# Performance work log

Hardware: AMD Instinct MI355X
Metric: run time of the kernel (lower is better)

Reference implementation:

```python
"""One inference step (prompt group + sample group) of a 2-layer hybrid decoder trunk.

Each layer (post-norm, DeepNorm residual scaling):
  z = x @ w_in   (one combined input projection; columns partitioned among the four mixers + branch gates)
  A: RG-LRU branch  (width-4 causal depthwise conv -> real-gated linear recurrence, gated by gelu branch)
  B: Conformer conv (GLU -> causal depthwise conv width 31 -> channel LayerNorm -> swish)
  C: multi-scale trailing mean pooling (windows 2/4/8/16 on 4 channel groups, minus token) -> per-group linear map * per-channel scale
  D: short gated conv  B * conv_w3(C * h)
  each branch projected to D_MODEL, merged by per-channel sigmoid gates, one output projection w_out
  x = LN(alpha*x + mix);  x = LN(alpha*x + SwiGLU(x))

Inputs:
  x_prompt (BATCH, SEQ, D_MODEL)               positions 0..SEQ-1, no past
  x_sample (DEC_BATCH, DEC_SEQ, D_MODEL)       positions PAST_LEN..PAST_LEN+DEC_SEQ-1
  state_rglru_h        (DEPTH, DEC_BATCH, W_MIX)               RG-LRU hidden state
  state_rglru_conv     (DEPTH, DEC_BATCH, RG_CONV-1, W_MIX)    last 3 conv-input rows
  state_conformer_conv (DEPTH, DEC_BATCH, CONF_CONV-1, W_MIX)  last 30 GLU-output rows
  state_pool           (DEPTH, DEC_BATCH, POOL_BUF, W_MIX)     last 15 pooling-input rows
  state_shortconv      (DEPTH, DEC_BATCH, SC_CONV-1, W_MIX)    last 2 rows of C*h
  followed by the weights (leading DEPTH axis).
Output tuple:
  (y_prompt (BATCH,SEQ,D_MODEL), y_sample (DEC_BATCH,DEC_SEQ,D_MODEL),
   prompt_rglru_h (DEPTH,BATCH,W_MIX), prompt_rglru_conv (DEPTH,BATCH,3,W_MIX),
   prompt_conformer_conv (DEPTH,BATCH,30,W_MIX), prompt_pool (DEPTH,BATCH,15,W_MIX),
   prompt_shortconv (DEPTH,BATCH,2,W_MIX),
   sample_rglru_h (DEPTH,DEC_BATCH,W_MIX), sample_rglru_conv (DEPTH,DEC_BATCH,3,W_MIX),
   sample_conformer_conv (DEPTH,DEC_BATCH,30,W_MIX), sample_pool (DEPTH,DEC_BATCH,15,W_MIX),
   sample_shortconv (DEPTH,DEC_BATCH,2,W_MIX))
"""
import jax, jax.numpy as jnp
from jax import lax

D_MODEL = 1024
BATCH = 8
SEQ = 2048
DEPTH = 2
DEC_BATCH = 128
DEC_SEQ = 4
PAST_LEN = 16384

W_MIX = 512
N_BRANCH = 4
RG_BLOCKS = 8
RG_BLOCK = W_MIX // RG_BLOCKS
RG_CONV = 4
RG_C = 8.0
CONF_CONV = 31
POOL_WINDOWS = (2, 4, 8, 16)
POOL_GROUPS = len(POOL_WINDOWS)
POOL_GW = W_MIX // POOL_GROUPS
POOL_BUF = max(POOL_WINDOWS) - 1
SC_CONV = 3
D_FF = -(-8 * D_MODEL // (3 * 256)) * 256
IN_COLS = 8 * W_MIX + N_BRANCH * D_MODEL
ALPHA = (2 * DEPTH) ** 0.25
BETA = (8 * DEPTH) ** -0.25
LN_EPS = 1e-5


def layer_norm(x, g, b):
    xf = x.astype(jnp.float32)
    mu = jnp.mean(xf, axis=-1, keepdims=True)
    var = jnp.mean(jnp.square(xf - mu), axis=-1, keepdims=True)
    y = (xf - mu) * lax.rsqrt(var + LN_EPS) * g.astype(jnp.float32) + b.astype(jnp.float32)
    return y.astype(x.dtype)


def causal_dwconv(buf, x, w):
    """buf (B, K-1, C) preceding rows, x (B, T, C), w (K, C); w[K-1] weighs the current row."""
    xp = jnp.concatenate([buf.astype(x.dtype), x], axis=1)
    y = lax.conv_general_dilated(xp, w[:, None, :].astype(x.dtype), window_strides=(1,), padding="VALID",
                                 dimension_numbers=("NWC", "WIO", "NWC"), feature_group_count=x.shape[-1])
    return y, xp[:, -(w.shape[0] - 1):]


def rg_lru(x, h0, w_a, b_a, w_x, b_x, lam):
    """x (B,T,W_MIX), h0 (B,W_MIX). h_t = a_t h_{t-1} + sqrt(1-a_t^2) (i_t x_t)."""
    bsz, t = x.shape[0], x.shape[1]
    xb = x.reshape(bsz, t, RG_BLOCKS, RG_BLOCK)
    r = jax.nn.sigmoid(jnp.einsum('btnc,ncd->btnd', xb, w_a).reshape(bsz, t, W_MIX) + b_a)
    i = jax.nn.sigmoid(jnp.einsum('btnc,ncd->btnd', xb, w_x).reshape(bsz, t, W_MIX) + b_x)
    log_a = -RG_C * r.astype(jnp.float32) * jax.nn.softplus(-lam.astype(jnp.float32))
    a = jnp.exp(log_a)
    mult = jnp.sqrt(-jnp.expm1(2.0 * log_a))
    b = mult * (i * x).astype(jnp.float32)
    b = b.at[:, 0].add(a[:, 0] * h0.astype(jnp.float32))

    def combine(left, right):
        return (left[0] * right[0], right[0] * left[1] + right[1])

    _, h = lax.associative_scan(combine, (a, b), axis=1)
    return h.astype(x.dtype), h[:, -1].astype(x.dtype)


def pool_mixer(buf, c, start, pool_w, pool_scale):
    """Trailing-window means (cumulative-sum form) minus token, per channel group."""
    bsz, t = c.shape[0], c.shape[1]
    p = jnp.concatenate([buf.astype(c.dtype), c], axis=1).astype(jnp.float32)
    cs = jnp.concatenate([jnp.zeros_like(p[:, :1]), jnp.cumsum(p, axis=1)], axis=1)
    pos = start + jnp.arange(t)
    outs = []
    for g, w in enumerate(POOL_WINDOWS):
        sl = slice(g * POOL_GW, (g + 1) * POOL_GW)
        hi = cs[:, POOL_BUF + 1:POOL_BUF + 1 + t, sl]
        lo = cs[:, POOL_BUF + 1 - w:POOL_BUF + 1 - w + t, sl]
        cnt = jnp.minimum(w, pos + 1).astype(jnp.float32)[None, :, None]
        outs.append((hi - lo) / cnt - p[:, POOL_BUF:, sl])
    m = jnp.concatenate(outs, axis=-1).astype(c.dtype).reshape(bsz, t, POOL_GROUPS, POOL_GW)
    y = jnp.einsum('btgc,gcd->btgd', m, pool_w).reshape(bsz, t, W_MIX) * pool_scale
    return y, p[:, -POOL_BUF:].astype(c.dtype)


def run_layer(x, h0, rg_buf, cf_buf, pool_buf, sc_buf, start,
              w_in, rg_conv_w, rg_conv_b, rg_w_a, rg_b_a, rg_w_x, rg_b_x, rg_lambda,
              cf_conv_w, cf_conv_b, cf_ln_g, cf_ln_b, pool_w, pool_scale, sc_conv_w,
              w_branch, w_out, ln1_g, ln1_b, w_ff_gate, w_ff_up, w_ff_down, ln2_g, ln2_b):
    z = x @ w_in
    a_x, a_gate, b_val, b_gate, c_in, d_b, d_c, d_h, gates = jnp.split(
        z, [W_MIX * k for k in range(1, 9)], axis=-1)
    a_conv, rg_buf_new = causal_dwconv(rg_buf, a_x, rg_conv_w)
    a_h, h_new = rg_lru(a_conv + rg_conv_b, h0, rg_w_a, rg_b_a, rg_w_x, rg_b_x, rg_lambda)
    y_a = a_h * jax.nn.gelu(a_gate)
    glu = b_val * jax.nn.sigmoid(b_gate)
    b_conv, cf_buf_new = causal_dwconv(cf_buf, glu, cf_conv_w)
    y_b = jax.nn.silu(layer_norm(b_conv + cf_conv_b, cf_ln_g, cf_ln_b))
    y_c, pool_buf_new = pool_mixer(pool_buf, c_in, start, pool_w, pool_scale)
    sc_conv, sc_buf_new = causal_dwconv(sc_buf, d_c * d_h, sc_conv_w)
    y_d = d_b * sc_conv
    gate_parts = jnp.split(gates, N_BRANCH, axis=-1)
    branches = (y_a, y_b, y_c, y_d)
    merged = jax.nn.sigmoid(gate_parts[0]) * (branches[0] @ w_branch[0])
    for n in range(1, N_BRANCH):
        merged = merged + jax.nn.sigmoid(gate_parts[n]) * (branches[n] @ w_branch[n])
    x = layer_norm(ALPHA * x + merged @ w_out, ln1_g, ln1_b)
    f = (jax.nn.silu(x @ w_ff_gate) * (x @ w_ff_up)) @ w_ff_down
    x = layer_norm(ALPHA * x + f, ln2_g, ln2_b)
    return x, h_new, rg_buf_new, cf_buf_new, pool_buf_new, sc_buf_new


def setup_inputs(seed: int = 0) -> dict:
    key = jax.random.key(seed)
    ks = iter(jax.random.split(key, 40))
    nrm = lambda shape, s: jax.random.normal(next(ks), shape, jnp.float32) * s
    u = jax.random.uniform(next(ks), (DEPTH, W_MIX), jnp.float32, 0.9, 0.999)
    a_base = u ** (1.0 / RG_C)
    rg_lambda = jnp.log(a_base) - jnp.log1p(-a_base)
    return {
        "x_prompt": nrm((BATCH, SEQ, D_MODEL), 1.0),
        "x_sample": nrm((DEC_BATCH, DEC_SEQ, D_MODEL), 1.0),
        "state_rglru_h": nrm((DEPTH, DEC_BATCH, W_MIX), 0.5),
        "state_rglru_conv": nrm((DEPTH, DEC_BATCH, RG_CONV - 1, W_MIX), 1.0),
        "state_conformer_conv": nrm((DEPTH, DEC_BATCH, CONF_CONV - 1, W_MIX), 0.5),
        "state_pool": nrm((DEPTH, DEC_BATCH, POOL_BUF, W_MIX), 1.0),
        "state_shortconv": nrm((DEPTH, DEC_BATCH, SC_CONV - 1, W_MIX), 1.0),
        "w_in": nrm((DEPTH, D_MODEL, IN_COLS), D_MODEL ** -0.5),
        "rg_conv_w": nrm((DEPTH, RG_CONV, W_MIX), RG_CONV ** -0.5),
        "rg_conv_b": nrm((DEPTH, W_MIX), 0.01),
        "rg_w_a": nrm((DEPTH, RG_BLOCKS, RG_BLOCK, RG_BLOCK), RG_BLOCK ** -0.5),
        "rg_b_a": nrm((DEPTH, W_MIX), 0.01),
        "rg_w_x": nrm((DEPTH, RG_BLOCKS, RG_BLOCK, RG_BLOCK), RG_BLOCK ** -0.5),
        "rg_b_x": nrm((DEPTH, W_MIX), 0.01),
        "rg_lambda": rg_lambda,
        "cf_conv_w": nrm((DEPTH, CONF_CONV, W_MIX), CONF_CONV ** -0.5),
        "cf_conv_b": nrm((DEPTH, W_MIX), 0.01),
        "cf_ln_g": 1.0 + nrm((DEPTH, W_MIX), 0.02),
        "cf_ln_b": nrm((DEPTH, W_MIX), 0.02),
        "pool_w": nrm((DEPTH, POOL_GROUPS, POOL_GW, POOL_GW), POOL_GW ** -0.5),
        "pool_scale": 1.0 + nrm((DEPTH, W_MIX), 0.1),
        "sc_conv_w": nrm((DEPTH, SC_CONV, W_MIX), SC_CONV ** -0.5),
        "w_branch": nrm((DEPTH, N_BRANCH, W_MIX, D_MODEL), BETA * W_MIX ** -0.5),
        "w_out": nrm((DEPTH, D_MODEL, D_MODEL), BETA * D_MODEL ** -0.5),
        "ln1_g": 1.0 + nrm((DEPTH, D_MODEL), 0.02),
        "ln1_b": nrm((DEPTH, D_MODEL), 0.02),
        "w_ff_gate": nrm((DEPTH, D_MODEL, D_FF), D_MODEL ** -0.5),
        "w_ff_up": nrm((DEPTH, D_MODEL, D_FF), D_MODEL ** -0.5),
        "w_ff_down": nrm((DEPTH, D_FF, D_MODEL), BETA * D_FF ** -0.5),
        "ln2_g": 1.0 + nrm((DEPTH, D_MODEL), 0.02),
        "ln2_b": nrm((DEPTH, D_MODEL), 0.02),
    }


def reference(x_prompt, x_sample, state_rglru_h, state_rglru_conv, state_conformer_conv, state_pool,
              state_shortconv, w_in, rg_conv_w, rg_conv_b, rg_w_a, rg_b_a, rg_w_x, rg_b_x, rg_lambda,
              cf_conv_w, cf_conv_b, cf_ln_g, cf_ln_b, pool_w, pool_scale, sc_conv_w, w_branch, w_out,
              ln1_g, ln1_b, w_ff_gate, w_ff_up, w_ff_down, ln2_g, ln2_b):
    weights = (w_in, rg_conv_w, rg_conv_b, rg_w_a, rg_b_a, rg_w_x, rg_b_x, rg_lambda,
               cf_conv_w, cf_conv_b, cf_ln_g, cf_ln_b, pool_w, pool_scale, sc_conv_w,
               w_branch, w_out, ln1_g, ln1_b, w_ff_gate, w_ff_up, w_ff_down, ln2_g, ln2_b)
    bp = x_prompt.shape[0]
    dt = x_prompt.dtype
    yp, ys = x_prompt, x_sample
    p_new = [[] for _ in range(5)]
    s_new = [[] for _ in range(5)]
    for l in range(DEPTH):
        wl = [w[l] for w in weights]
        zero_states = (jnp.zeros((bp, W_MIX), dt),
                       jnp.zeros((bp, RG_CONV - 1, W_MIX), dt),
                       jnp.zeros((bp, CONF_CONV - 1, W_MIX), dt),
                       jnp.zeros((bp, POOL_BUF, W_MIX), dt),
                       jnp.zeros((bp, SC_CONV - 1, W_MIX), dt))
        outp = run_layer(yp, *zero_states, 0, *wl)
        outs = run_layer(ys, state_rglru_h[l], state_rglru_conv[l], state_conformer_conv[l],
                         state_pool[l], state_shortconv[l], PAST_LEN, *wl)
        yp, ys = outp[0], outs[0]
        for k in range(5):
            p_new[k].append(outp[k + 1])
            s_new[k].append(outs[k + 1])
    p_h, p_rgc, p_cf, p_pool, p_sc = [jnp.stack(v, axis=0) for v in p_new]
    s_h, s_rgc, s_cf, s_pool, s_sc = [jnp.stack(v, axis=0) for v in s_new]
    return (yp, ys, p_h, p_rgc, p_cf, p_pool, p_sc, s_h, s_rgc, s_cf, s_pool, s_sc)
```

## Files before the change

### kernel.hip

```cpp
#include <hip/hip_runtime.h>
#include <cstdio>
#include <cstdint>

#ifndef PROBE_REP
#define PROBE_REP 0
#endif
#define NREP(k) (1 + ((PROBE_REP >> (k)) & 1))
#ifndef PROBE2
#define PROBE2 0
#endif
#define NREP2(j) (1 + ((PROBE2 >> (j)) & 1))
#ifndef MK_SPLIT
#define MK_SPLIT 0
#endif

constexpr int DM = 1024, WMIX = 512, NPB = 8, SEQ = 2048, NSB = 128, DSEQ = 4;
constexpr int MP = NPB * SEQ, MS = NSB * DSEQ, M = MP + MS;
constexpr int FF = 2816, INC = 8192, ZC = 3072, YC = 2048, GC = 4096;
constexpr float LN_EPS = 1e-5f, ALPHA = 1.41421356237f;
constexpr size_t O_Y = 0, O_PH = (size_t)M * DM, O_PRGC = O_PH + 8192, O_PCF = O_PRGC + 24576, O_PPOOL = O_PCF + 245760, O_PSC = O_PPOOL + 122880,
                 O_SH = O_PSC + 16384, O_SRGC = O_SH + 131072, O_SCF = O_SRGC + 393216, O_SPOOL = O_SCF + 3932160, O_SSC = O_SPOOL + 1966080, O_END = O_SSC + 262144;
static_assert(O_END == 24403968, "output map");

__device__ __forceinline__ int opqv(int v) { asm volatile("" : "+v"(v)); return v; }
__device__ __forceinline__ int lane_now() { int l; asm volatile("v_mbcnt_lo_u32_b32 %0, -1, 0\n\tv_mbcnt_hi_u32_b32 %0, -1, %0" : "=v"(l)); return l; }
__device__ __forceinline__ int opqs(int v) { asm volatile("" : "+s"(v)); return v; }
namespace pg8 {
#define PG8_LAS __attribute__((address_space(3)))
typedef unsigned short bf16_t;
typedef short bf16x8 __attribute__((ext_vector_type(8)));
typedef float f32x4 __attribute__((ext_vector_type(4)));
typedef float f32x2 __attribute__((ext_vector_type(2)));
typedef unsigned u32x4 __attribute__((ext_vector_type(4)));
typedef unsigned u32x2 __attribute__((ext_vector_type(2)));
typedef _Float16 f16x4 __attribute__((ext_vector_type(4)));
typedef _Float16 f16x8 __attribute__((ext_vector_type(8)));
constexpr int BM = 256, BK = 64, HALF = 128, HTB = HALF * BK * 2, STAGE_BYTES = 8 * HTB, NXCD = 8, WGM = 8;

__host__ __device__ __forceinline__ int lds_byte(int r, int c) { const int st = (r >> 4) * 2 + (c >> 5), rr = r & 15, cc = c & 31, ob = rr * 64 + cc * 2; return st * 1024 + (ob ^ (((ob >> 9) & 1) << 5)); }
__host__ __device__ __forceinline__ void stage_rc(int b, int& R, int& C) { const int st = b / 1024, sb = b % 1024, swz = sb ^ (((sb >> 9) & 1) << 5); R = (st >> 1) * 16 + swz / 64; C = (st & 1) * 32 + (swz % 64) / 2; }
__host__ __device__ __forceinline__ int perm32(int rho) { const int n = rho >> 4, i = rho & 15; return 8 * (i >> 2) + 4 * n + (i & 3); }

struct Unit { int pm, pn, nt, mode, aux; long offA, offB; };
struct Gemm { const bf16_t* A; const bf16_t* Bt; int lda, ldb; const bf16_t* As; };

enum { SK_PLAIN = 0, SK_P3 = 1, SK_P4 = 2, SK_P6 = 3 };
struct UnitOrder {
    int kind, nN, nwgP, nS, ntP, G, c; long offA_s; const unsigned* ready = nullptr; unsigned need = 0; unsigned* doneP = nullptr; unsigned* doneS = nullptr; bool remap = false;
    __device__ __forceinline__ void init(int kind_, int N_, int K_, int G_, int c_, long offA_s_, bool prompt = true, bool sample = true) { kind = kind_; nN = N_ / BM; nwgP = prompt ? 64 * nN : 0; ntP = K_ / BK; G = G_; c = c_; offA_s = offA_s_;
        nS = !sample ? 0 : kind_ == SK_PLAIN ? 2 * nN : kind_ == SK_P3 ? 32 : kind_ == SK_P4 ? 128 : 88; }
    __device__ __forceinline__ bool next(int i, Unit& u, const Gemm& g) const {
        const long L = (long)i * G + c; const long ra = (long)BM * g.lda * 2, rb = (long)BM * g.ldb * 2;
        if (L < nwgP) {
            int wgid = (int)L; { const int q = nwgP / NXCD, xcd = wgid % NXCD, off = wgid / NXCD; wgid = xcd * q + off; }
            const int nig = WGM * nN; u.pm = (wgid / nig) * WGM + ((wgid % nig) % WGM); u.pn = (wgid % nig) / WGM;
            u.nt = ntP; u.mode = 0; u.aux = 0; u.offA = u.pm * ra; u.offB = u.pn * rb; return true; }
        int s = (int)(L - nwgP);
        if (remap) { const int r = c & 63, h = c >> 6; if (i != 1) return false;
            if (kind == SK_P3) { if (r >= 8) return false; s = h * 8 + r; } else { if (r < 8 || r >= 40) return false; s = h * 32 + r - 8; } }
        if (s >= nS) return false;
        if (kind == SK_PLAIN) { u.pm = 64 + (s & 1); u.pn = s >> 1; u.nt = ntP; u.mode = 0; u.aux = 0; u.offA = u.pm * ra; u.offB = u.pn * rb; }
        else if (kind == SK_P3) { const int n = s & 3, tile = s >> 2; u.pm = 64 + (tile & 1); u.pn = tile >> 1; u.nt = 8; u.mode = 1; u.aux = n; u.offA = u.pm * ra + 1024 * n; u.offB = u.pn * rb + 1024 * n; }
        else if (kind == SK_P4) { const int ch = s & 15, tile = s >> 4, n = ch >> 2, kin = (ch & 3) * 256; u.pm = 64 + (tile & 1); u.pn = tile >> 1; u.nt = 4; u.mode = 1; u.aux = ch;
            u.offA = ((long)(n * 512 + (u.pm - 64) * 256) * 1024 + kin) * 2; u.offB = u.pn * rb + kin * 2; }
        else { const int ch = s % 11, tile = s / 11; u.pm = 64 + (tile & 1); u.pn = tile >> 1; u.nt = 4; u.mode = 1; u.aux = ch; u.offA = u.pm * ra + 512 * ch; u.offB = u.pn * rb + 512 * ch; }
        return true;
    }
    __device__ __forceinline__ void a_ready(const Unit& u, int wid) const {
        if (ready == nullptr || u.pm < 64) return;
        if (wid == 0) { unsigned spins = 0;
            while ((unsigned)__builtin_amdgcn_readfirstlane(__hip_atomic_load(ready, __ATOMIC_RELAXED, __HIP_MEMORY_SCOPE_AGENT)) < need) { __builtin_amdgcn_s_sleep(2); if (++spins > (1u << 20)) break; }
            __builtin_amdgcn_fence(__ATOMIC_ACQUIRE, "agent");
            asm volatile("s_waitcnt vmcnt(0)" ::: "memory"); }
        asm volatile("" ::: "memory"); __builtin_amdgcn_s_barrier(); asm volatile("" ::: "memory");
    }
    __device__ __forceinline__ void unit_done(const Unit& u, int wid) const {
        if (doneP == nullptr) return;
        asm volatile("s_waitcnt vmcnt(0)" ::: "memory"); __builtin_amdgcn_s_barrier(); asm volatile("" ::: "memory");
        if (wid == 0) { if (lane_now() == 0) { __builtin_amdgcn_fence(__ATOMIC_RELEASE, "agent"); asm volatile("s_waitcnt vmcnt(0)" ::: "memory");
            __hip_atomic_fetch_add(u.pm < 64 ? doneP : doneS, 1u, __ATOMIC_RELAXED, __HIP_MEMORY_SCOPE_AGENT); } }
    }
};

__device__ __forceinline__ unsigned cvt_pk_bf16(float lo, float hi) { unsigned r; asm volatile("v_cvt_pk_bf16_f32 %0, %1, %2" : "=v"(r) : "v"(lo), "v"(hi)); return r; }
__device__ __forceinline__ float sigmoidf_fast(float x) { return __builtin_amdgcn_rcpf(1.0f + __builtin_amdgcn_exp2f(-1.44269504089f * x)); }
__device__ __forceinline__ float gelu_tanh(float x) { const float t = x * x, y = x * fmaf(t, -0.10294324f, -2.3022082f); return x * __builtin_amdgcn_rcpf(1.0f + __builtin_amdgcn_exp2f(y)); }

__device__ __forceinline__ void acc_zero(f32x4 (&acc)[2][2][4][2]) {
#pragma unroll
    for (int a = 0; a < 2; ++a)
#pragma unroll
        for (int b = 0; b < 2; ++b)
#pragma unroll
            for (int m = 0; m < 4; ++m)
#pragma unroll
                for (int n = 0; n < 2; ++n) acc[a][b][m][n] = (f32x4){0.f, 0.f, 0.f, 0.f};
}
__device__ __forceinline__ float* state_ptr(float* out, int R, int keep, int layer, size_t p_off, size_t s_off) {
    if (R < MP) { const int b = R >> 11, j = (R & 2047) - (2048 - keep); return j < 0 ? nullptr : out + p_off + (size_t)((layer * 8 + b) * keep + j) * 512; }
    const int s = (R - MP) >> 2, j = (R & 3) + keep - 4; return j < 0 ? nullptr : out + s_off + (size_t)((layer * 128 + s) * keep + j) * 512;
}

struct EpiMix {
    static constexpr bool PERM = true, MIDK = false;
    __device__ __forceinline__ void init(f32x4 (&acc)[2][2][4][2], const Unit&, int, int) const { acc_zero(acc); }
    bf16_t* Z; float* out; int layer;
    __device__ __forceinline__ void midk(f32x4 (&)[2][2][4][2], const Unit&, int, int, int, int, int) const {}
    __device__ __forceinline__ void operator()(f32x4 (&acc)[2][2][4][2], const Unit& u, int wr, int wc, int fr_, int fq_) const {
        const int lane_ = lane_now(), fr = lane_ & 15, fq = lane_ >> 4; (void)fr_; (void)fq_;
        const int pn = u.pn; int type, zcol, keep = 0, scol = 0; size_t poff = 0, soff = 0;
        if (pn < 2) { type = 0; zcol = 256 * pn; keep = 3; scol = zcol; poff = O_PRGC; soff = O_SRGC; }
        else if (pn < 4) { type = 1; zcol = 512 + 256 * (pn - 2); }
        else if (pn < 8) { type = 2; zcol = 1024 + 128 * (pn - 4); keep = 30; scol = 128 * (pn - 4); poff = O_PCF; soff = O_SCF; }
        else if (pn < 10) { type = 0; zcol = 1536 + 256 * (pn - 8); keep = 15; scol = 256 * (pn - 8); poff = O_PPOOL; soff = O_SPOOL; }
        else if (pn < 12) { type = 0; zcol = 2048 + 256 * (pn - 10); }
        else { type = 3; zcol = 2560 + 128 * (pn - 12); keep = 2; scol = 128 * (pn - 12); poff = O_PSC; soff = O_SSC; }
        const bool tail = keep != 0 && (u.pm >= 64 || (u.pm & 7) == 7);
        const int row0 = u.pm * BM + wr * 64 + fr, cl = wc * 32 + 8 * fq;
        if (type < 2) {
#pragma unroll
            for (int ai = 0; ai < 2; ++ai)
#pragma unroll
                for (int m = 0; m < 4; ++m) { const int R = row0 + ai * HALF + m * 16; bf16_t* rowp = Z + (size_t)R * ZC + zcol + cl;
                    float* sp = tail ? state_ptr(out, R, keep, layer, poff, soff) : nullptr;
#pragma unroll
                    for (int bj = 0; bj < 2; ++bj) { f32x4 v0 = acc[ai][bj][m][0], v1 = acc[ai][bj][m][1];
                        if (type == 1) { v0 = (f32x4){gelu_tanh(v0[0]), gelu_tanh(v0[1]), gelu_tanh(v0[2]), gelu_tanh(v0[3])}; v1 = (f32x4){gelu_tanh(v1[0]), gelu_tanh(v1[1]), gelu_tanh(v1[2]), gelu_tanh(v1[3])}; }
                        u32x4 w; w.x = cvt_pk_bf16(v0[0], v0[1]); w.y = cvt_pk_bf16(v0[2], v0[3]); w.z = cvt_pk_bf16(v1[0], v1[1]); w.w = cvt_pk_bf16(v1[2], v1[3]);
                        *(u32x4*)(rowp + bj * HALF) = w;
                        if (sp) { *(f32x4*)(sp + scol + cl + bj * HALF) = v0; *(f32x4*)(sp + scol + cl + bj * HALF + 4) = v1; } } }
        } else {
#pragma unroll
            for (int ai = 0; ai < 2; ++ai)
#pragma unroll
                for (int m = 0; m < 4; ++m) { const int R = row0 + ai * HALF + m * 16; bf16_t* rowp = Z + (size_t)R * ZC + zcol + cl;
                    float* sp = tail ? state_ptr(out, R, keep, layer, poff, soff) : nullptr;
                    f32x4 v0, v1; const f32x4 a0 = acc[ai][0][m][0], a1 = acc[ai][0][m][1], b0 = acc[ai][1][m][0], b1 = acc[ai][1][m][1];
                    if (type == 2) {
#pragma unroll
                        for (int i = 0; i < 4; ++i) { v0[i] = a0[i] * sigmoidf_fast(b0[i]); v1[i] = a1[i] * sigmoidf_fast(b1[i]); }
                    } else { v0 = a0 * b0; v1 = a1 * b1; }
                    u32x4 w; w.x = cvt_pk_bf16(v0[0], v0[1]); w.y = cvt_pk_bf16(v0[2], v0[3]); w.z = cvt_pk_bf16(v1[0], v1[1]); w.w = cvt_pk_bf16(v1[2], v1[3]);
                    *(u32x4*)rowp = w;
                    if (sp) { *(f32x4*)(sp + scol + cl) = v0; *(f32x4*)(sp + scol + cl + 4) = v1; } }
        }
    }
};

struct EpiGate {
    static constexpr bool PERM = true, MIDK = false;
    __device__ __forceinline__ void init(f32x4 (&acc)[2][2][4][2], const Unit&, int, int) const { acc_zero(acc); }
    _Float16* G;
    __device__ __forceinline__ void midk(f32x4 (&)[2][2][4][2], const Unit&, int, int, int, int, int) const {}
    __device__ __forceinline__ void operator()(f32x4 (&acc)[2][2][4][2], const Unit& u, int wr, int wc, int fr_, int fq_) const {
        const int lane_ = lane_now(), fr = lane_ & 15, fq = lane_ >> 4; (void)fr_; (void)fq_;
        const int row0 = u.pm * BM + wr * 64 + fr, ch0 = 64 * u.pn + 16 * wc + 4 * fq; const bool plain = u.pm >= 64;
#pragma unroll
        for (int ai = 0; ai < 2; ++ai)
#pragma unroll
            for (int m = 0; m < 4; ++m) { const int R = row0 + ai * HALF + m * 16; _Float16* gp = G + (size_t)R * GC + ch0;
                f16x4 r0, r1, r2, g3;
#pragma unroll
                for (int i = 0; i < 4; ++i) {
                    const float d0 = 1.f + __builtin_amdgcn_exp2f(__builtin_amdgcn_fmed3f(acc[ai][0][m][0][i], -15.f, 15.f)), d1 = 1.f + __builtin_amdgcn_exp2f(__builtin_amdgcn_fmed3f(acc[ai][0][m][1][i], -15.f, 15.f));
                    const float d2 = 1.f + __builtin_amdgcn_exp2f(__builtin_amdgcn_fmed3f(acc[ai][1][m][0][i], -15.f, 15.f)), d3 = 1.f + __builtin_amdgcn_exp2f(__builtin_amdgcn_fmed3f(acc[ai][1][m][1][i], -15.f, 15.f));
                    const float i0 = __builtin_amdgcn_rcpf(d0), i1 = __builtin_amdgcn_rcpf(d1), i2 = __builtin_amdgcn_rcpf(d2), i3 = __builtin_amdgcn_rcpf(d3);
                    if (plain) { r0[i] = (_Float16)i0; r1[i] = (_Float16)i1; r2[i] = (_Float16)i2; }
                    else { r0[i] = (_Float16)(d1 * i0); r1[i] = (_Float16)(d2 * i1); r2[i] = (_Float16)(d3 * i2); }
                    g3[i] = (_Float16)i3; }
                *(f16x4*)(gp) = r0; *(f16x4*)(gp + 1024) = r1; *(f16x4*)(gp + 2048) = r2; *(f16x4*)(gp + 3072) = g3; }
    }
};

struct EpiMerge {
    static constexpr bool PERM = true, MIDK = true;
    __device__ __forceinline__ void init(f32x4 (&acc)[2][2][4][2], const Unit&, int, int) const { acc_zero(acc); }
    const _Float16* G; bf16_t* O; bf16_t* Os;
    __device__ __forceinline__ void scale(f32x4 (&acc)[2][2][4][2], const Unit& u, int seg, int wr, int wc) const {
        const int lane_ = lane_now(), fr = lane_ & 15, fq = lane_ >> 4;
        const int row0 = u.pm * BM + wr * 64 + fr, c0 = 1024 * seg + 256 * u.pn + wc * 32 + 8 * fq;
#pragma unroll
        for (int ai = 0; ai < 2; ++ai)
#pragma unroll
            for (int m = 0; m < 4; ++m) { const _Float16* gp = G + (size_t)(row0 + ai * HALF + m * 16) * GC + c0;
#pragma unroll
                for (int bj = 0; bj < 2; ++bj) { const f16x8 f = *(const f16x8*)(gp + bj * HALF);
                    acc[ai][bj][m][0] *= (f32x4){(float)f[0], (float)f[1], (float)f[2], (float)f[3]}; acc[ai][bj][m][1] *= (f32x4){(float)f[4], (float)f[5], (float)f[6], (float)f[7]}; } }
    }
    __device__ __forceinline__ void midk(f32x4 (&acc)[2][2][4][2], const Unit& u, int seg, int wr, int wc, int, int) const { scale(acc, u, seg, wr, wc); }
    __device__ __forceinline__ void operator()(f32x4 (&acc)[2][2][4][2], const Unit& u, int wr, int wc, int, int) const {
        scale(acc, u, u.mode ? u.aux : 3, wr, wc);
        const int lane_ = lane_now(), fr = lane_ & 15, fq = lane_ >> 4;
        const int row0 = (u.mode ? (u.pm - 64) * BM + 512 * u.aux : u.pm * BM) + wr * 64 + fr, c0 = 256 * u.pn + wc * 32 + 8 * fq;
        bf16_t* O = u.mode ? Os : this->O;
#pragma unroll
        for (int ai = 0; ai < 2; ++ai)
#pragma unroll
            for (int m = 0; m < 4; ++m) { bf16_t* rowp = O + (size_t)(row0 + ai * HALF + m * 16) * DM + c0;
#pragma unroll
                for (int bj = 0; bj < 2; ++bj) { const f32x4 v0 = acc[ai][bj][m][0], v1 = acc[ai][bj][m][1];
                    u32x4 w; w.x = cvt_pk_bf16(v0[0], v0[1]); w.y = cvt_pk_bf16(v0[2], v0[3]); w.z = cvt_pk_bf16(v1[0], v1[1]); w.w = cvt_pk_bf16(v1[2], v1[3]); *(u32x4*)(rowp + bj * HALF) = w; } }
    }
};

struct PanelStats {
    unsigned* xbuf;
    unsigned* cnt;
    __device__ __forceinline__ void run(const f32x4 (&v)[2][2][4][2], const Unit& u, int wr, int wc, PG8_LAS unsigned char* lds, int wid) const {
        const int lane = lane_now(), fr = lane & 15, fq = lane >> 4;
        PG8_LAS f32x2* P = (PG8_LAS f32x2*)lds;
        PG8_LAS f32x2* S = (PG8_LAS f32x2*)(lds + 8192);
#pragma unroll
        for (int ai = 0; ai < 2; ++ai)
#pragma unroll
            for (int m = 0; m < 4; ++m) {
                float s = 0.f;
#pragma unroll
                for (int bj = 0; bj < 2; ++bj)
#pragma unroll
                    for (int n = 0; n < 2; ++n) { const f32x4 x = v[ai][bj][m][n]; s += (x[0] + x[1]) + (x[2] + x[3]); }
                s += __builtin_bit_cast(float, __builtin_amdgcn_ds_bpermute((lane ^ 16) << 2, __builtin_bit_cast(int, s))); s += __builtin_bit_cast(float, __builtin_amdgcn_ds_bpermute((lane ^ 32) << 2, __builtin_bit_cast(int, s)));
                const float mw = s * (1.0f / 64.0f); float q = 0.f;
#pragma unroll
                for (int bj = 0; bj < 2; ++bj)
#pragma unroll
                    for (int n = 0; n < 2; ++n) { const f32x4 d = v[ai][bj][m][n] - mw; q += (d[0] * d[0] + d[1] * d[1]) + (d[2] * d[2] + d[3] * d[3]); }
                q += __builtin_bit_cast(float, __builtin_amdgcn_ds_bpermute((lane ^ 16) << 2, __builtin_bit_cast(int, q))); q += __builtin_bit_cast(float, __builtin_amdgcn_ds_bpermute((lane ^ 32) << 2, __builtin_bit_cast(int, q)));
                if (fq == 0) P[(ai * HALF + wr * 64 + m * 16 + fr) * 4 + wc] = (f32x2){mw, q};
            }
        asm volatile("s_waitcnt lgkmcnt(0)" ::: "memory"); __builtin_amdgcn_s_barrier(); asm volatile("" ::: "memory");
        const int row = wid * 32 + (lane & 31);
        if (lane < 32) {
            const f32x2 a = P[row * 4 + 0], b = P[row * 4 + 1], c = P[row * 4 + 2], d = P[row * 4 + 3];
            const float mt = (a.x + b.x + c.x + d.x) * 0.25f;
            const float da = a.x - mt, db = b.x - mt, dc = c.x - mt, dd = d.x - mt;
            const float m2 = (a.y + b.y) + (c.y + d.y) + 64.0f * ((da * da + db * db) + (dc * dc + dd * dd));
            unsigned long long* slot = (unsigned long long*)xbuf + ((size_t)(u.pm * BM + row) * 4 + u.pn);
            __hip_atomic_store(slot, ((unsigned long long)__float_as_uint(m2) << 32) | __float_as_uint(mt), __ATOMIC_RELAXED, __HIP_MEMORY_SCOPE_AGENT);
        }
        asm volatile("s_waitcnt vmcnt(0)" ::: "memory");
        if (lane == 0) __hip_atomic_fetch_add(cnt + 64 * u.pm, 1u, __ATOMIC_RELAXED, __HIP_MEMORY_SCOPE_AGENT);
        if (wid == 0) {
            unsigned spins = 0;
            while ((unsigned)__builtin_amdgcn_readfirstlane(__hip_atomic_load(cnt + 64 * u.pm, __ATOMIC_RELAXED, __HIP_MEMORY_SCOPE_AGENT)) < 32u) { __builtin_amdgcn_s_sleep(2); if (++spins > (1u << 20)) break; }
            __builtin_amdgcn_fence(__ATOMIC_ACQUIRE, "agent");
        }
        asm volatile("s_waitcnt vmcnt(0) lgkmcnt(0)" ::: "memory"); __builtin_amdgcn_s_barrier(); asm volatile("" ::: "memory");
        if (lane < 32) {
            const unsigned long long* slot = (const unsigned long long*)xbuf + (size_t)(u.pm * BM + row) * 4; float mt[4], m2[4]; float ms = 0.f;
#pragma unroll
            for (int t = 0; t < 4; ++t) { const unsigned long long w = __hip_atomic_load(slot + t, __ATOMIC_RELAXED, __HIP_MEMORY_SCOPE_AGENT); mt[t] = __uint_as_float((unsigned)w); m2[t] = __uint_as_float((unsigned)(w >> 32)); ms += mt[t]; }
            const float mean = ms * 0.25f; float q = 0.f;
#pragma unroll
            for (int t = 0; t < 4; ++t) { const float dm = mt[t] - mean; q += m2[t] + 256.0f * dm * dm; }
            S[row] = (f32x2){mean, __builtin_amdgcn_rsqf(q * (1.0f / 1024.0f) + LN_EPS)};
        }
        asm volatile("s_waitcnt lgkmcnt(0)" ::: "memory"); __builtin_amdgcn_s_barrier(); asm volatile("" ::: "memory");
    }
};
struct EpiRes {
    static constexpr bool PERM = false, MIDK = false;
    __device__ __forceinline__ void init(f32x4 (&acc)[2][2][4][2], const Unit& u, int wr, int wc) const {
        if (u.mode) { acc_zero(acc); return; }
        const int lane_ = lane_now(), fr = lane_ & 15, fq = lane_ >> 4;
        const size_t e0 = (size_t)(u.pm * BM + wr * 64 + fr) * DM + 256 * u.pn + wc * 32 + 4 * fq;
        if (base16) {
#pragma unroll
            for (int ai = 0; ai < 2; ++ai)
#pragma unroll
                for (int m = 0; m < 4; ++m)
#pragma unroll
                    for (int bj = 0; bj < 2; ++bj)
#pragma unroll
                        for (int n = 0; n < 2; ++n) { const u32x2 w = *(const u32x2*)(base16 + e0 + (size_t)(ai * HALF + m * 16) * DM + bj * HALF + n * 16);
                            acc[ai][bj][m][n] = (f32x4){__uint_as_float(w.x << 16), __uint_as_float(w.x & 0xffff0000u), __uint_as_float(w.y << 16), __uint_as_float(w.y & 0xffff0000u)} * ALPHA; }
            return; }
#pragma unroll
        for (int ai = 0; ai < 2; ++ai)
#pragma unroll
            for (int m = 0; m < 4; ++m)
#pragma unroll
                for (int bj = 0; bj < 2; ++bj)
#pragma unroll
                    for (int n = 0; n < 2; ++n) acc[ai][bj][m][n] = *(const f32x4*)(baseP + e0 + (size_t)(ai * HALF + m * 16) * DM + bj * HALF + n * 16) * ALPHA;
    }
    const float* baseP; const bf16_t* base16; float* out; bf16_t* xb; const float* lng; const float* lnb; float* slab; PanelStats st; PG8_LAS unsigned char* xlds; int wid;
    __device__ __forceinline__ void midk(f32x4 (&)[2][2][4][2], const Unit&, int, int, int, int, int) const {}
    __device__ __forceinline__ void operator()(f32x4 (&acc)[2][2][4][2], const Unit& u, int wr, int wc, int fr_, int fq_) const {
        const int lane_ = lane_now(), fr = lane_ & 15, fq = lane_ >> 4; (void)fr_; (void)fq_;
        const int row0 = u.pm * BM + wr * 64 + fr, c0 = 256 * u.pn + wc * 32 + 4 * fq;
        if (u.mode) {
#pragma unroll
            for (int ai = 0; ai < 2; ++ai)
#pragma unroll
                for (int m = 0; m < 4; ++m) { float* op = slab + ((size_t)u.aux * 512 + (row0 - MP) + ai * HALF + m * 16) * DM + c0;
#pragma unroll
                    for (int bj = 0; bj < 2; ++bj)
#pragma unroll
                        for (int n = 0; n < 2; ++n) *(f32x4*)(op + bj * HALF + n * 16) = acc[ai][bj][m][n]; }
            return; }
        st.run(acc, u, wr, wc, xlds, wid);
        const PG8_LAS f32x2* S = (const PG8_LAS f32x2*)(xlds + 8192);
#pragma unroll
        for (int bj = 0; bj < 2; ++bj)
#pragma unroll
            for (int n = 0; n < 2; ++n) { const int cc = c0 + bj * HALF + n * 16; const f32x4 gv = *(const f32x4*)(lng + cc), bv = *(const f32x4*)(lnb + cc);
#pragma unroll
                for (int ai = 0; ai < 2; ++ai)
#pragma unroll
                    for (int m = 0; m < 4; ++m) { const int r = ai * HALF + wr * 64 + m * 16 + fr; const f32x2 sr = S[r]; const size_t off = (size_t)(u.pm * BM + r) * DM + cc;
                        const f32x4 o = (acc[ai][bj][m][n] - sr.x) * sr.y * gv + bv; if (out) *(f32x4*)(out + off) = o;
                        if (xb) { u32x2 w; w.x = cvt_pk_bf16(o[0], o[1]); w.y = cvt_pk_bf16(o[2], o[3]); *(u32x2*)(xb + off) = w; }
                        if (m & 1) asm volatile("" ::: "memory"); } }
    }
};

struct EpiSwi {
    static constexpr bool PERM = true, MIDK = false;
    __device__ __forceinline__ void init(f32x4 (&acc)[2][2][4][2], const Unit&, int, int) const { acc_zero(acc); }
    bf16_t* H;
    __device__ __forceinline__ void midk(f32x4 (&)[2][2][4][2], const Unit&, int, int, int, int, int) const {}
    __device__ __forceinline__ void operator()(f32x4 (&acc)[2][2][4][2], const Unit& u, int wr, int wc, int fr_, int fq_) const {
        const int lane_ = lane_now(), fr = lane_ & 15, fq = lane_ >> 4; (void)fr_; (void)fq_;
        const int row0 = u.pm * BM + wr * 64 + fr, c0 = 128 * u.pn + wc * 32 + 8 * fq;
#pragma unroll
        for (int ai = 0; ai < 2; ++ai)
#pragma unroll
            for (int m = 0; m < 4; ++m) { bf16_t* rowp = H + (size_t)(row0 + ai * HALF + m * 16) * FF + c0;
                const f32x4 g0 = acc[ai][0][m][0], g1 = acc[ai][0][m][1], u0 = acc[ai][1][m][0], u1 = acc[ai][1][m][1]; f32x4 v0, v1;
#pragma unroll
                for (int i = 0; i < 4; ++i) { v0[i] = g0[i] * sigmoidf_fast(g0[i]) * u0[i]; v1[i] = g1[i] * sigmoidf_fast(g1[i]) * u1[i]; }
                u32x4 w; w.x = cvt_pk_bf16(v0[0], v0[1]); w.y = cvt_pk_bf16(v0[2], v0[3]); w.z = cvt_pk_bf16(v1[0], v1[1]); w.w = cvt_pk_bf16(v1[2], v1[3]);
                *(u32x4*)rowp = w; }
    }
};

template <class Epi, class Sched, bool ALIGN_EPI>
__device__ __forceinline__ void gemm_phase(PG8_LAS unsigned char* lds, const Gemm g, const Sched& S, const Epi& E, int wave_id) {
    const int wid = opqs(wave_id), lane = lane_now(), tid = wid * 64 + lane, wr = wid >> 2, wc = wid & 3, fr = lane & 15, fq = lane >> 4;
    unsigned voffA[2], voffB[2];
#pragma unroll
    for (int i = 0; i < 2; ++i) { int R, C; stage_rc(tid * 16 + i * 8192, R, C); const int Rb = Epi::PERM ? ((R & ~31) + perm32(R & 31)) : R;
        voffA[i] = (unsigned)(R * g.lda + C) * 2u; voffB[i] = (unsigned)(Rb * g.ldb + C) * 2u; }
    const size_t kstep = (size_t)(BK * 2);
    const size_t hstepA = (size_t)HALF * g.lda * 2, hstepB = (size_t)HALF * g.ldb * 2;
    const unsigned ldsw = (unsigned)wid * 1024u;
    const int aoff = lds_byte(wr * 64 + fr, fq * 8), boff = lds_byte(wc * 32 + fr, fq * 8);
#define PG8_SA(b, h) (((b) * 2 + (h)) * HTB)
#define PG8_SB(b, h) ((4 + (b) * 2 + (h)) * HTB)
#define PG8_STAGE(bufoff, gbase, voff) do { _Pragma("unroll") for (int _i = 0; _i < 2; ++_i) \
        __builtin_amdgcn_global_load_lds((const unsigned*)((const char*)(gbase) + (voff)[_i]), (PG8_LAS unsigned*)(lds + (bufoff) + ldsw + _i * 8192), 16, 0, 0); } while (0)
#define PG8_LDA(dst, b, h) do { _Pragma("unroll") for (int m = 0; m < 4; ++m) _Pragma("unroll") for (int k = 0; k < 2; ++k) dst[m][k] = *(const PG8_LAS bf16x8*)(lds + PG8_SA(b, h) + aoff + m * 2048 + k * 1024); } while (0)
#define PG8_LDB(dst, b, h) do { _Pragma("unroll") for (int n = 0; n < 2; ++n) _Pragma("unroll") for (int k = 0; k < 2; ++k) dst[n][k] = *(const PG8_LAS bf16x8*)(lds + PG8_SB(b, h) + boff + n * 2048 + k * 1024); } while (0)
#define PG8_MMA(ai, bj, At, Bt) do { __builtin_amdgcn_s_setprio(1); _Pragma("unroll") for (int m = 0; m < 4; ++m) _Pragma("unroll") for (int n = 0; n < 2; ++n) _Pragma("unroll") for (int k = 0; k < 2; ++k) \
        acc[ai][bj][m][n] = __builtin_amdgcn_mfma_f32_16x16x32_bf16(Bt[n][k], At[m][k], acc[ai][bj][m][n], 0, 0, 0); __builtin_amdgcn_s_setprio(0); } while (0)
#define PG8_WAIT_V(n) asm volatile("s_waitcnt vmcnt(" #n ")" ::: "memory")
#define PG8_WAIT_L(n) asm volatile("s_waitcnt lgkmcnt(" #n ")" ::: "memory")
#define PG8_BAR __builtin_amdgcn_s_barrier()
#define PG8_SCHED __builtin_amdgcn_sched_barrier(0)
    Unit cur, nxt; int ui = 0;
    if (!S.next(0, cur, g)) return;
    f32x4 acc[2][2][4][2];
    E.init(acc, cur, wr, wc);
    bf16x8 At[4][2], B0[2][2], B1[2][2];
    const char* cA = (const char*)(cur.mode ? g.As : g.A) + cur.offA; const char* cB = (const char*)g.Bt + cur.offB;
    PG8_STAGE(PG8_SB(0, 0), cB, voffB); PG8_STAGE(PG8_SB(0, 1), cB + hstepB, voffB); PG8_STAGE(PG8_SA(0, 0), cA, voffA); PG8_STAGE(PG8_SA(0, 1), cA + hstepA, voffA);
    if (wr == 1) PG8_BAR;
    PG8_WAIT_V(2); PG8_BAR;
    PG8_STAGE(PG8_SB(1, 0), cB + kstep, voffB); PG8_STAGE(PG8_SA(1, 0), cA + kstep, voffA); PG8_STAGE(PG8_SB(1, 1), cB + hstepB + kstep, voffB);
    PG8_WAIT_V(6); PG8_BAR;
    for (;;) {
        const bool has_next = S.next(ui + 1, nxt, g);
        const char* nA = has_next ? (const char*)(nxt.mode ? g.As : g.A) + nxt.offA : cA; const char* nB = has_next ? (const char*)g.Bt + nxt.offB : cB;
        const int nt = cur.nt, TSEG = Epi::MIDK ? 8 : nt;
        for (int t0 = 0; t0 < nt; t0 += TSEG) {
        if constexpr (Epi::MIDK) { if (t0 != 0) { PG8_SCHED; E.midk(acc, cur, t0 / TSEG - 1, wr, wc, 0, 0); PG8_SCHED; } }
#pragma unroll 1
        for (int t = t0; t < t0 + TSEG; t += 2) {
            const bool last = (t == nt - 2);
            if (last && has_next) S.a_ready(nxt, wid);
            const char* a1 = cA + (size_t)(t + 1) * kstep;
            const char* a2 = last ? nA : cA + (size_t)(t + 2) * kstep; const char* b2 = last ? nB : cB + (size_t)(t + 2) * kstep;
            const char* a3 = a2 + kstep; const char* b3 = b2 + kstep;
            PG8_LDB(B0, 0, 0); PG8_LDB(B1, 0, 1); PG8_SCHED; PG8_LDA(At, 0, 0); PG8_STAGE(PG8_SA(1, 1), a1 + hstepA, voffA);
            PG8_WAIT_V(8); PG8_WAIT_L(0); PG8_BAR; PG8_MMA(0, 0, At, B0); PG8_MMA(0, 1, At, B1); PG8_BAR; PG8_SCHED;
            PG8_LDA(At, 0, 1); PG8_STAGE(PG8_SB(0, 0), b2, voffB); PG8_STAGE(PG8_SB(0, 1), b2 + hstepB, voffB); PG8_STAGE(PG8_SA(0, 0), a2, voffA);
            PG8_WAIT_V(8); PG8_WAIT_L(0); PG8_BAR; PG8_MMA(1, 0, At, B0); PG8_MMA(1, 1, At, B1); PG8_BAR; PG8_SCHED;
            PG8_LDB(B0, 1, 0); PG8_LDB(B1, 1, 1); PG8_SCHED; PG8_LDA(At, 1, 0); PG8_STAGE(PG8_SA(0, 1), a2 + hstepA, voffA);
            PG8_WAIT_V(8); PG8_WAIT_L(0); PG8_BAR; PG8_MMA(0, 0, At, B0); PG8_MMA(0, 1, At, B1); PG8_BAR; PG8_SCHED;
            PG8_LDA(At, 1, 1); PG8_STAGE(PG8_SB(1, 0), b3, voffB); PG8_STAGE(PG8_SB(1, 1), b3 + hstepB, voffB); PG8_STAGE(PG8_SA(1, 0), a3, voffA);
            PG8_WAIT_V(8); PG8_WAIT_L(0); PG8_BAR; PG8_MMA(1, 0, At, B0); PG8_MMA(1, 1, At, B1); PG8_BAR; PG8_SCHED;
        }
        }
        if constexpr (ALIGN_EPI) { if (wr == 0) PG8_BAR; }
        E(acc, cur, wr, wc, 0, 0);
        S.unit_done(cur, wid);
        if (!has_next) break;
        cur = nxt; cA = nA; cB = nB; ++ui;
        E.init(acc, cur, wr, wc);
        if constexpr (ALIGN_EPI) { if (wr == 1) PG8_BAR; }
    }
    PG8_WAIT_V(0);
    if constexpr (!ALIGN_EPI) { if (wr == 0) PG8_BAR; }
    PG8_BAR;
#undef PG8_SA
#undef PG8_SB
#undef PG8_STAGE
#undef PG8_LDA
#undef PG8_LDB
#undef PG8_MMA
#undef PG8_WAIT_V
#undef PG8_WAIT_L
#undef PG8_BAR
#undef PG8_SCHED
}
}

constexpr int NWAVES = 8;
constexpr int NPHASE = 19;
constexpr size_t MiB = 1u << 20;
constexpr size_t WS_CTL = 0, CTL_ZERO_BYTES = 1 * MiB;
constexpr size_t WS_WA = 1 * MiB;
constexpr size_t WS_XB = 18 * MiB;
constexpr size_t WS_Y = 51 * MiB;
constexpr size_t WS_ZG = 117 * MiB;
constexpr size_t WS_BT3 = 249 * MiB, WS_BT4 = 253 * MiB, WS_BT5 = WS_WA, WS_BT6 = WS_ZG + 108 * MiB;
constexpr size_t WS_MB4S = WS_WA + 13 * MiB;
constexpr size_t WS_SLAB = WS_Y;
constexpr size_t WS_END = 255 * MiB;
static_assert(WS_XB + (size_t)M * DM * 2 <= WS_Y && WS_Y + (size_t)M * YC * 2 <= WS_ZG && WS_ZG + (size_t)M * GC * 2 <= WS_BT3 && WS_SLAB + (size_t)16 * 512 * DM * 4 <= WS_Y + 40 * MiB && WS_Y + 40 * MiB + 4 * 512 * 1024 <= WS_ZG, "ws map");
static_assert((size_t)M * FF * 2 <= 108 * MiB && WS_BT5 + (size_t)2 * FF * DM * 2 <= WS_MB4S && WS_MB4S + 4 * MiB <= WS_XB && WS_BT6 + (size_t)DM * FF * 2 <= WS_BT3, "ws map 2");
constexpr int CW_DN = 12288 + 64 * 8;
constexpr int CW_P0 = 65536;
constexpr int CW_RDY = 12288;
constexpr int CW_TMO = 0, CW_CODE = 1, CW_BAR = 4096, CW_SEAM = 16384, SEAM_BANK = 8192;
constexpr size_t WS_XCH = WS_Y + 40 * MiB;
constexpr int XLDS_OFF = 131072 + 1024;
constexpr int RING_OFF = 0, RING_BYTES = 131072;
constexpr int LDSCTL_OFF = RING_BYTES, MISC_OFF = LDSCTL_OFF + 320;
constexpr int LDS_BYTES = 147456;

#define GAS __attribute__((address_space(1)))
#define LAS __attribute__((address_space(3)))
typedef unsigned short bf16;
typedef unsigned v4u __attribute__((ext_vector_type(4)));
typedef unsigned v2u __attribute__((ext_vector_type(2)));
typedef float f32x4 __attribute__((ext_vector_type(4)));
typedef float f32x2 __attribute__((ext_vector_type(2)));
typedef short bf16x8 __attribute__((ext_vector_type(8)));
typedef GAS unsigned gu32;
#define RLX_AGENT __ATOMIC_RELAXED, __HIP_MEMORY_SCOPE_AGENT
#define LDS_WAIT() asm volatile("s_waitcnt lgkmcnt(0)" ::: "memory")
#define VM_WAIT() asm volatile("s_waitcnt vmcnt(0)" ::: "memory")
__device__ __forceinline__ unsigned pk2(float lo, float hi) { return pg8::cvt_pk_bf16(lo, hi); }
__device__ __forceinline__ float bflo(unsigned v) { return __uint_as_float(v << 16); }
__device__ __forceinline__ float bfhi(unsigned v) { return __uint_as_float(v & 0xffff0000u); }
__device__ __forceinline__ float bf1(unsigned short h) { return __uint_as_float((unsigned)h << 16); }
__device__ __forceinline__ unsigned short f2bf(float f) { return (unsigned short)(pg8::cvt_pk_bf16(f, 0.f) & 0xffffu); }

#define XB_TMO      128
#define XB_XCNT(j)  (256  + 64 * (j))
#define XB_XSUB(j)  (1280 + 64 * (j))
#define XB_XGEN(j)  (2304 + 64 * (j))
#define XB_TOP      3328
#define XB_TOPGEN   3392
#define XCD_BAR_WORDS 3456
#define XB_SPIN_CAP (1u << 18)
__device__ __forceinline__ unsigned xb_ld(unsigned* p)              { return __hip_atomic_load(p, __ATOMIC_RELAXED, __HIP_MEMORY_SCOPE_AGENT); }
__device__ __forceinline__ unsigned xb_add(unsigned* p, unsigned v) { return __hip_atomic_fetch_add(p, v, __ATOMIC_RELAXED, __HIP_MEMORY_SCOPE_AGENT); }
__device__ __forceinline__ unsigned xb_xcc_id() { return (unsigned)__builtin_amdgcn_s_getreg((3 << 11) | 20) & 0xFu; }
#define XB_SPIN(cond, bar) do { unsigned _sp = 0; while (cond) { __builtin_amdgcn_s_sleep(1); \
    if ((++_sp & 255u) == 0u) { if (xb_ld(&(bar)[XB_TMO])) break; if (_sp > XB_SPIN_CAP) { atomicAdd(&(bar)[XB_TMO], 1u); break; } } } } while (0)
struct XcdBarrier { unsigned* bar; unsigned x; volatile LAS unsigned* st; };
__device__ __forceinline__ XcdBarrier xcd_barrier_post(unsigned* bar, volatile LAS unsigned* st) {
    XcdBarrier b; b.bar = bar; b.x = xb_xcc_id(); b.st = st;
    if (threadIdx.x == 0) (void)xb_add(&bar[XB_XCNT(b.x)], 1u);
    return b;
}
__device__ __forceinline__ void xcd_barrier_complete(unsigned* bar, unsigned x, unsigned& nloc, unsigned& nx) {
    const unsigned G = gridDim.x * gridDim.y * gridDim.z;
    unsigned sum, cnt, mine, sp = 0u;
    for (;;) {
        sum = 0u; cnt = 0u; mine = 0u;
#pragma unroll
        for (unsigned j = 0; j < 16; ++j) { const unsigned c = xb_ld(&bar[XB_XCNT(j)]); sum += c; cnt += (c > 0u) ? 1u : 0u; mine = (j == x) ? c : mine; }
        if (sum == G) break;
        __builtin_amdgcn_s_sleep(1);
        if ((++sp & 255u) == 0u) { if (xb_ld(&bar[XB_TMO])) break; if (sp > XB_SPIN_CAP) { atomicAdd(&bar[XB_TMO], 1u); break; } }
    }
    nloc = mine > 0u ? mine : 1u; nx = cnt > 0u ? cnt : 1u;
}
__device__ __forceinline__ void xcd_barrier(const XcdBarrier& b) {
    asm volatile("s_waitcnt vmcnt(0)" ::: "memory");
    __syncthreads();
    if (threadIdx.x == 0) {
        unsigned* bar = b.bar;
        __builtin_amdgcn_s_waitcnt(0);
        unsigned nloc = b.st[0], nx = b.st[1];
        if (nloc == 0u) { xcd_barrier_complete(bar, b.x, nloc, nx); b.st[0] = nloc; b.st[1] = nx; }
        const unsigned old = xb_add(&bar[XB_XSUB(b.x)], 1u);
        const unsigned gen = old / nloc;
        if (old + 1u == (gen + 1u) * nloc) {
            __builtin_amdgcn_fence(__ATOMIC_RELEASE, "agent");
            asm volatile("s_waitcnt vmcnt(0)" ::: "memory");
            const unsigned og = xb_add(&bar[XB_TOP], 1u);
            const unsigned tg = og / nx;
            if (og + 1u == (tg + 1u) * nx) xb_add(&bar[XB_TOPGEN], 1u);
            else XB_SPIN(xb_ld(&bar[XB_TOPGEN]) == tg, bar);
            __builtin_amdgcn_fence(__ATOMIC_ACQUIRE, "agent");
            xb_add(&bar[XB_XGEN(b.x)], 1u);
            asm volatile("s_waitcnt vmcnt(0)" ::: "memory");
        } else {
            XB_SPIN(xb_ld(&bar[XB_XGEN(b.x)]) == gen, bar);
            __builtin_amdgcn_fence(__ATOMIC_ACQUIRE, "agent");
            asm volatile("s_waitcnt vmcnt(0)" ::: "memory");
        }
    }
    __syncthreads();
}

struct Frame {
    LAS unsigned char* lds;
    volatile LAS unsigned* MISC;
    gu32* ctl;
    int tid, lane, wave, G, bid;
    const float* const* in;
    float* out;
    unsigned char* ws;
};
enum { I_XP = 0, I_XS, I_SH, I_SRGC, I_SCF, I_SPOOL, I_SSC, I_WIN, I_RGCW, I_RGCB, I_RGWA, I_RGBA, I_RGWX, I_RGBX, I_LAM, I_CFW, I_CFB, I_CFG, I_CFBB, I_POOLW, I_POOLS, I_SCW,
       I_WBR, I_WOUT, I_LN1G, I_LN1B, I_WG, I_WU, I_WD, I_LN2G, I_LN2B };

__device__ __forceinline__ float shfl_idx(float v, int src_lane) { return __builtin_bit_cast(float, __builtin_amdgcn_ds_bpermute(src_lane << 2, __builtin_bit_cast(int, v))); }
__device__ __forceinline__ float wave_sum(float v, int lane) {
#pragma unroll
    for (int o = 1; o < 64; o <<= 1) v += shfl_idx(v, lane ^ o);
    return v;
}

enum { RM_ID = 0, RM_WIN = 1, RM_GU = 2 };
template <int MODE> __device__ __forceinline__ int rowmap(int s, int extra) {
    if (MODE == RM_ID) return s;
    if (MODE == RM_GU) return 256 * (s >> 7) + (s & 127) + extra;
    if (s < 1024) return s;
    if (s < 2048) { const int j = ((s - 1024) >> 7) & 3; return 1024 + 256 * j + (s >= 1536 ? 128 : 0) + (s & 127); }
    if (s < 3072) return s;
    if (s < 4096) { const int j = ((s - 3072) >> 7) & 3; return 3072 + 256 * j + (s >= 3584 ? 128 : 0) + (s & 127); }
    const int g = (s - 4096) >> 10, ch = s & 1023, pn = ch >> 6, chl = ch & 63, wc = chl >> 4, fq = (chl >> 2) & 3, i = chl & 3;
    return 4096 + 256 * pn + 128 * (g >> 1) + 32 * wc + 8 * fq + 4 * (g & 1) + i;
}
template <int MODE>
__device__ __forceinline__ void transpose_item(const float* W, int K, int N, bf16* WT, int dst_ld, int dst_koff, int extra, LAS float* scr, int item, int lane, int nb0, int nnb) {
    const int kb = item / nnb, nb = nb0 + item % nnb, k0 = 64 * kb, n0 = 32 * nb;
    { float tv[32];
      const float* wp = W + (size_t)(k0 + (lane >> 5)) * N + n0 + (lane & 31);
#pragma unroll
      for (int i = 0; i < 32; ++i) tv[i] = wp[(size_t)(2 * i) * N];
#pragma unroll
      for (int i = 0; i < 32; ++i) scr[(2 * i + (lane >> 5)) * 33 + (lane & 31)] = tv[i]; }
    LDS_WAIT(); asm volatile("" ::: "memory");
    const int c = lane & 7; const float sc = (MODE == RM_WIN && n0 >= 4096) ? -1.44269504089f : 1.0f;
#pragma unroll
    for (int j = 0; j < 4; ++j) { const int n = (lane >> 3) + 8 * j; const LAS float* s = scr + (8 * c) * 33 + n;
        v4u o; o.x = pk2(s[0 * 33] * sc, s[1 * 33] * sc); o.y = pk2(s[2 * 33] * sc, s[3 * 33] * sc); o.z = pk2(s[4 * 33] * sc, s[5 * 33] * sc); o.w = pk2(s[6 * 33] * sc, s[7 * 33] * sc);
        *(GAS v4u*)(WT + (size_t)rowmap<MODE>(n0 + n, extra) * dst_ld + dst_koff + k0 + 8 * c) = o; }
    LDS_WAIT(); asm volatile("" ::: "memory");
}
template <int MODE>
__device__ __forceinline__ void convert_matrix(Frame& F, const float* W, int K, int N, bf16* WT, int dst_ld, int dst_koff, int extra, int gw, int NGW, int first = 0, int nb0 = 0, int nnb = 0) {
    LAS float* scr = (LAS float*)(F.lds + RING_OFF + F.wave * 16384);
    if (nnb == 0) nnb = N / 32;
    const int nitems = (K / 64) * nnb;
    int it0 = gw - first; if (it0 < 0) it0 += ((-it0 + NGW - 1) / NGW) * NGW;
    for (int it = it0; it < nitems; it += NGW) transpose_item<MODE>(W, K, N, WT, dst_ld, dst_koff, extra, scr, it, F.lane, nb0, nnb);
}
__device__ __forceinline__ void compose_pool(Frame& F, int layer, bf16* Bt3, int gw, int NGW, int first = 0) {
    const float* pw = F.in[I_POOLW] + (size_t)layer * 4 * 128 * 128; const float* ps = F.in[I_POOLS] + layer * 512; const float* Wb2 = F.in[I_WBR] + ((size_t)layer * 4 + 2) * 512 * 1024;
    const int lane = F.lane;
    LAS float* Pl = (LAS float*)(F.lds + RING_OFF + F.wave * 16384);
    int id0 = gw - first; if (id0 < 0) id0 += ((-id0 + NGW - 1) / NGW) * NGW;
    for (int id = id0; id < 512; id += NGW) {
        const int g = __builtin_amdgcn_readfirstlane(id >> 7), c0 = __builtin_amdgcn_readfirstlane(8 * ((id >> 3) & 15)), d0 = 128 * (id & 7) + 2 * lane;
#pragma unroll
        for (int k = 0; k < 4; ++k) { const int idx4 = lane + 64 * k, i = idx4 >> 5, e4 = (idx4 & 31) * 4;
            const f32x4 pv = *(const GAS f32x4*)(pw + ((size_t)g * 128 + c0 + i) * 128 + e4), sv = *(const GAS f32x4*)(ps + 128 * g + e4);
            Pl[(e4 + 0) * 8 + i] = pv.x * sv.x; Pl[(e4 + 1) * 8 + i] = pv.y * sv.y; Pl[(e4 + 2) * 8 + i] = pv.z * sv.z; Pl[(e4 + 3) * 8 + i] = pv.w * sv.w; }
        LDS_WAIT(); asm volatile("" ::: "memory");
        f32x2 acc[8];
#pragma unroll
        for (int i = 0; i < 8; ++i) acc[i] = (f32x2){0.f, 0.f};
        const float* wrow = Wb2 + (size_t)(128 * g) * 1024 + d0;
#pragma unroll 1
        for (int e0 = 0; e0 < 128; e0 += 8) {
            f32x2 wv[8];
#pragma unroll
            for (int k = 0; k < 8; ++k) wv[k] = *(const GAS f32x2*)(wrow + (size_t)(e0 + k) * 1024);
#pragma unroll
            for (int k = 0; k < 8; ++k) { const f32x4 p0 = *(const LAS f32x4*)(Pl + (e0 + k) * 8), p1 = *(const LAS f32x4*)(Pl + (e0 + k) * 8 + 4);
#pragma unroll
                for (int i = 0; i < 4; ++i) { acc[i] += wv[k] * p0[i]; acc[4 + i] += wv[k] * p1[i]; } }
        }
        v4u o0, o1;
        o0.x = pk2(acc[0].x, acc[1].x); o0.y = pk2(acc[2].x, acc[3].x); o0.z = pk2(acc[4].x, acc[5].x); o0.w = pk2(acc[6].x, acc[7].x);
        o1.x = pk2(acc[0].y, acc[1].y); o1.y = pk2(acc[2].y, acc[3].y); o1.z = pk2(acc[4].y, acc[5].y); o1.w = pk2(acc[6].y, acc[7].y);
        *(GAS v4u*)(Bt3 + (size_t)d0 * 2048 + 1024 + 128 * g + c0) = o0; *(GAS v4u*)(Bt3 + (size_t)(d0 + 1) * 2048 + 1024 + 128 * g + c0) = o1;
        LDS_WAIT(); asm volatile("" ::: "memory");
    }
}

__device__ __forceinline__ const float* xrow_in(Frame& F, int m) { return m < MP ? F.in[I_XP] + (size_t)m * DM : F.in[I_XS] + (size_t)(m - MP) * DM; }
template <int NR>
__device__ __forceinline__ void x_rows(Frame& F, bf16* XB, int m0) {
    f32x4 v[NR][4];
#pragma unroll
    for (int k = 0; k < NR; ++k) { const GAS f32x4* xr = (const GAS f32x4*)xrow_in(F, m0 + k) + F.lane;
#pragma unroll
        for (int j = 0; j < 4; ++j) v[k][j] = xr[64 * j]; }
#pragma unroll
    for (int k = 0; k < NR; ++k) { GAS v2u* o = (GAS v2u*)(XB + (size_t)(m0 + k) * DM) + F.lane;
#pragma unroll
        for (int j = 0; j < 4; ++j) o[64 * j] = (v2u){pk2(v[k][j].x, v[k][j].y), pk2(v[k][j].z, v[k][j].w)}; }
}
__device__ __forceinline__ void x_to_bf16(Frame& F, bf16* XB, gu32* ctr) {
    const int gw = F.bid * NWAVES + F.wave, NGW = F.G * NWAVES;
    if (F.G != 256) { for (int m0 = 4 * gw; m0 < M; m0 += 4 * NGW) x_rows<4>(F, XB, m0); return; }
    unsigned claim = 0;
    if (F.tid == 0) claim = __hip_atomic_fetch_add((unsigned*)ctr, 1u, __ATOMIC_RELAXED, __HIP_MEMORY_SCOPE_AGENT);
    x_rows<4>(F, XB, 4 * gw);
    for (int it = 0;; ++it) {
        volatile LAS unsigned* slot = F.MISC + 32 + (it & 1);
        if (F.tid == 0) *slot = claim;
        __syncthreads();
        const int c = __builtin_amdgcn_readfirstlane((int)*slot);
        if (c >= (M - 8192) / 16) break;
        if (F.tid == 0) claim = __hip_atomic_fetch_add((unsigned*)ctr, 1u, __ATOMIC_RELAXED, __HIP_MEMORY_SCOPE_AGENT);
        x_rows<2>(F, XB, 8192 + 16 * c + 2 * F.wave);
    }
}
__device__ __forceinline__ void ln_rows(Frame& F, const float* V, float* O, const float* g, const float* b, bf16* XB, const float* sbase, const float* slab, int nslab, int wg0 = 0) {
    const int gw = ((F.bid - wg0 + F.G) % F.G) * NWAVES + F.wave, NGW = F.G * NWAVES;
    f32x4 gv[4], bv[4];
#pragma unroll
    for (int j = 0; j < 4; ++j) { gv[j] = ((const GAS f32x4*)g)[F.lane + 64 * j]; bv[j] = ((const GAS f32x4*)b)[F.lane + 64 * j]; }
    for (int m = MP + gw; m < M; m += NGW) {
        const GAS f32x4* xr = (const GAS f32x4*)(V + (size_t)m * DM) + F.lane; GAS f32x4* orow = (GAS f32x4*)(O + (size_t)m * DM) + F.lane;
        f32x4 v[4]; float s = 0.f;
#pragma unroll
        for (int j = 0; j < 4; ++j) v[j] = xr[64 * j];
        if (m >= MP) { const GAS f32x4* br = (const GAS f32x4*)(sbase + (size_t)(m - MP) * DM) + F.lane;
#pragma unroll
            for (int j = 0; j < 4; ++j) v[j] = br[64 * j] * ALPHA;
            for (int sl = 0; sl < nslab; sl += 4) {
                f32x4 t[4][4];
#pragma unroll
                for (int k = 0; k < 4; ++k) { const GAS f32x4* sr = (const GAS f32x4*)(slab + ((size_t)(sl + k < nslab ? sl + k : sl) * 512 + (m - MP)) * DM) + F.lane;
#pragma unroll
                    for (int j = 0; j < 4; ++j) t[k][j] = sr[64 * j]; }
#pragma unroll
                for (int k = 0; k < 4; ++k) if (sl + k < nslab) {
#pragma unroll
                    for (int j = 0; j < 4; ++j) v[j] += t[k][j]; } } }
#pragma unroll
        for (int j = 0; j < 4; ++j) s += (v[j].x + v[j].y) + (v[j].z + v[j].w);
        const float mean = wave_sum(s, F.lane) * (1.f / DM); float s2 = 0.f;
#pragma unroll
        for (int j = 0; j < 4; ++j) { v[j] = v[j] - mean; s2 += (v[j].x * v[j].x + v[j].y * v[j].y) + (v[j].z * v[j].z + v[j].w * v[j].w); }
        const float rstd = __builtin_amdgcn_rsqf(wave_sum(s2, F.lane) * (1.f / DM) + LN_EPS);
#pragma unroll
        for (int j = 0; j < 4; ++j) { v[j] = v[j] * rstd * gv[j] + bv[j]; orow[64 * j] = v[j]; }
        if (XB) { GAS v2u* o = (GAS v2u*)(XB + (size_t)m * DM) + F.lane;
#pragma unroll
            for (int j = 0; j < 4; ++j) o[64 * j] = (v2u){pk2(v[j].x, v[j].y), pk2(v[j].z, v[j].w)}; }
    }
}

__device__ __forceinline__ void publish_ready(Frame& F, gu32* ctr) {
    VM_WAIT(); __syncthreads();
    if (F.tid == 0) { __builtin_amdgcn_fence(__ATOMIC_RELEASE, "agent"); asm volatile("s_waitcnt vmcnt(0)" ::: "memory"); __hip_atomic_fetch_add((unsigned*)ctr, 1u, __ATOMIC_RELAXED, __HIP_MEMORY_SCOPE_AGENT); }
}
__device__ __forceinline__ void wait_ready(Frame& F, gu32* ctr, unsigned need) {
    if (F.wave == 0) { unsigned spins = 0;
        while ((unsigned)__builtin_amdgcn_readfirstlane(__hip_atomic_load((unsigned*)ctr, __ATOMIC_RELAXED, __HIP_MEMORY_SCOPE_AGENT)) < need) { __builtin_amdgcn_s_sleep(2); if (++spins > (1u << 20)) break; }
        __builtin_amdgcn_fence(__ATOMIC_ACQUIRE, "agent"); asm volatile("s_waitcnt vmcnt(0)" ::: "memory"); }
    __syncthreads();
}
__device__ __forceinline__ float softplusf_acc(float x) { return fmaxf(x, 0.f) + log1pf(__expf(-fabsf(x))); }
__device__ __forceinline__ float expm1_neg(float x) {
    const float p = x * (1.f + x * (0.5f + x * (1.f / 6.f + x * (1.f / 24.f + x * (1.f / 120.f + x * (1.f / 720.f + x * (1.f / 5040.f)))))));
    return x > -0.25f ? p : __expf(x) - 1.f;
}
constexpr int PATCH_STRIDE = 144;

struct ALane {
    float cwD[4], cbD, ba, bx, ck;
    bf16x8 Ba[4][2], Bx[4][2];
};
constexpr int PATCH_BYTES = 5120, ASLOT_OFF = 8 * PATCH_BYTES;
__device__ __forceinline__ void a_setup(Frame& F, int layer, int n, int q, ALane& L) {
    const int c = F.lane & 15, kg = F.lane >> 4, och = 64 * n + 16 * q + c;
    const float* cw = F.in[I_RGCW] + (size_t)layer * 4 * 512 + 64 * n; const float* cb = F.in[I_RGCB] + layer * 512 + 64 * n;
#pragma unroll
    for (int j = 0; j < 4; ++j) L.cwD[j] = cw[j * 512 + 16 * q + c];
    L.cbD = cb[16 * q + c];
    L.ck = 8.0f * softplusf_acc(-F.in[I_LAM][layer * 512 + och]);
    const float* wa = F.in[I_RGWA] + ((size_t)layer * 8 + n) * 4096 + 16 * q + c; const float* wx = F.in[I_RGWX] + ((size_t)layer * 8 + n) * 4096 + 16 * q + c;
    float wav[16], wxv[16], cbv[16];
#pragma unroll
    for (int e = 0; e < 16; ++e) { const int k = (e < 8 ? 8 * kg + e : 32 + 8 * kg + (e - 8)); wav[e] = wa[k * 64]; wxv[e] = wx[k * 64]; cbv[e] = cb[k]; }
#pragma unroll
    for (int j = 0; j < 4; ++j) { float t[16];
#pragma unroll
        for (int e = 0; e < 16; ++e) t[e] = cw[j * 512 + (e < 8 ? 8 * kg + e : 32 + 8 * kg + (e - 8))];
        L.Ba[j][0] = __builtin_bit_cast(bf16x8, (v4u){pk2(wav[0] * t[0], wav[1] * t[1]), pk2(wav[2] * t[2], wav[3] * t[3]), pk2(wav[4] * t[4], wav[5] * t[5]), pk2(wav[6] * t[6], wav[7] * t[7])});
        L.Ba[j][1] = __builtin_bit_cast(bf16x8, (v4u){pk2(wav[8] * t[8], wav[9] * t[9]), pk2(wav[10] * t[10], wav[11] * t[11]), pk2(wav[12] * t[12], wav[13] * t[13]), pk2(wav[14] * t[14], wav[15] * t[15])});
        L.Bx[j][0] = __builtin_bit_cast(bf16x8, (v4u){pk2(wxv[0] * t[0], wxv[1] * t[1]), pk2(wxv[2] * t[2], wxv[3] * t[3]), pk2(wxv[4] * t[4], wxv[5] * t[5]), pk2(wxv[6] * t[6], wxv[7] * t[7])});
        L.Bx[j][1] = __builtin_bit_cast(bf16x8, (v4u){pk2(wxv[8] * t[8], wxv[9] * t[9]), pk2(wxv[10] * t[10], wxv[11] * t[11]), pk2(wxv[12] * t[12], wxv[13] * t[13]), pk2(wxv[14] * t[14], wxv[15] * t[15])}); }
    float sa = 0.f, sx = 0.f;
#pragma unroll
    for (int e = 0; e < 16; ++e) { sa = fmaf(cbv[e], wav[e], sa); sx = fmaf(cbv[e], wxv[e], sx); }
    sa += shfl_idx(sa, F.lane ^ 16); sa += shfl_idx(sa, F.lane ^ 32); sx += shfl_idx(sx, F.lane ^ 16); sx += shfl_idx(sx, F.lane ^ 32);
    L.ba = F.in[I_RGBA][layer * 512 + och] + sa; L.bx = F.in[I_RGBX][layer * 512 + och] + sx;
}
__device__ __forceinline__ void a_block(const ALane& L, const LAS unsigned char* patch, int rowA0, int baseD, int q, int lane, float (&a)[4], float (&bb)[4]) {
    const int c = lane & 15, kg = lane >> 4;
    f32x4 accR = (f32x4){0.f, 0.f, 0.f, 0.f}, accI = (f32x4){0.f, 0.f, 0.f, 0.f};
#pragma unroll
    for (int j = 0; j < 4; ++j) { const LAS unsigned char* rp = patch + (rowA0 + j) * PATCH_STRIDE + 16 * kg;
        const bf16x8 A0 = *(const LAS bf16x8*)rp, A1 = *(const LAS bf16x8*)(rp + 64);
        accR = __builtin_amdgcn_mfma_f32_16x16x32_bf16(A0, L.Ba[j][0], accR, 0, 0, 0); accR = __builtin_amdgcn_mfma_f32_16x16x32_bf16(A1, L.Ba[j][1], accR, 0, 0, 0);
        accI = __builtin_amdgcn_mfma_f32_16x16x32_bf16(A0, L.Bx[j][0], accI, 0, 0, 0); accI = __builtin_amdgcn_mfma_f32_16x16x32_bf16(A1, L.Bx[j][1], accI, 0, 0, 0); }
    float pv[7];
#pragma unroll
    for (int k = 0; k < 7; ++k) pv[k] = bf1(*(const LAS unsigned short*)(patch + (baseD + k) * PATCH_STRIDE + 2 * (16 * q + c)));
#pragma unroll
    for (int r = 0; r < 4; ++r) {
        const float xd = L.cbD + L.cwD[0] * pv[r] + L.cwD[1] * pv[r + 1] + L.cwD[2] * pv[r + 2] + L.cwD[3] * pv[r + 3];
        const float rr = pg8::sigmoidf_fast(accR[r] + L.ba), ii = pg8::sigmoidf_fast(accI[r] + L.bx);
        const float la = -L.ck * rr;
        const float av = __builtin_amdgcn_exp2f(1.44269504089f * la);
        a[r] = av; bb[r] = __builtin_amdgcn_sqrtf(fmaxf(1.f - av * av, 0.f)) * (ii * xd);
    }
}
struct BlkScan { float Ac[4], Bc[4], EA, EB, WA, WB; };
__device__ __forceinline__ void blk_scan(const float (&a)[4], const float (&bb)[4], int lane, BlkScan& S) {
    const int c = lane & 15, g = lane >> 4;
    S.Ac[0] = a[0]; S.Bc[0] = bb[0];
#pragma unroll
    for (int r = 1; r < 4; ++r) { S.Ac[r] = a[r] * S.Ac[r - 1]; S.Bc[r] = a[r] * S.Bc[r - 1] + bb[r]; }
    float IA = S.Ac[3], IB = S.Bc[3];
    { const float pa = shfl_idx(IA, lane - 16), pb = shfl_idx(IB, lane - 16); if (g >= 1) { IB = IA * pb + IB; IA = IA * pa; } }
    { const float pa = shfl_idx(IA, lane - 32), pb = shfl_idx(IB, lane - 32); if (g >= 2) { IB = IA * pb + IB; IA = IA * pa; } }
    S.EA = shfl_idx(IA, lane - 16); S.EB = shfl_idx(IB, lane - 16); if (g == 0) { S.EA = 1.f; S.EB = 0.f; }
    S.WA = shfl_idx(IA, 48 + c); S.WB = shfl_idx(IB, 48 + c);
}
__device__ __forceinline__ void a_prompt_item(Frame& F, int layer, int item, const bf16* Z, bf16* Y) {
    const int b = item >> 5, n = (item >> 2) & 7, q = item & 3, lane = opqv(F.lane), w = F.wave, c = lane & 15, g = lane >> 4, och = 64 * n + 16 * q + c;
    ALane L; a_setup(F, layer, n, q, L);
    LAS unsigned char* patch = F.lds + RING_OFF + w * PATCH_BYTES;
    LAS f32x2* slots = (LAS f32x2*)(F.lds + RING_OFF + ASLOT_OFF);
    const bf16* Zb = Z + (size_t)b * SEQ * ZC; bf16* Yb = Y + (size_t)b * SEQ * YC;
    float hrun = 0.f;
    v4u pf[5];
    auto load_patch = [&](int tb) {
#pragma unroll
        for (int k = 0; k < 5; ++k) { const int ci = lane + 64 * k, pr = ci >> 3, cc = ci & 7, t = tb - 3 + pr;
            pf[k] = (ci < 280 && t >= 0) ? *(const GAS v4u*)(Zb + (size_t)t * ZC + 64 * n + 8 * cc) : (v4u){0u, 0u, 0u, 0u}; }
    };
    load_patch(32 * w);
    for (int it = 0; it < 8; ++it) {
        const int tb = 256 * it + 32 * w;
#pragma unroll
        for (int k = 0; k < 5; ++k) { const int ci = lane + 64 * k, pr = ci >> 3, cc = ci & 7; if (ci < 280) *(LAS v4u*)(patch + pr * PATCH_STRIDE + 16 * cc) = pf[k]; }
        if (it < 7) load_patch(tb + 256);
        unsigned short gav[8];
#pragma unroll
        for (int r = 0; r < 8; ++r) gav[r] = ((const GAS unsigned short*)Zb)[(unsigned)((tb + 16 * (r >> 2) + 4 * g + (r & 3)) * ZC + 512 + och)];
        asm volatile("" ::: "memory");
        float a0[4], b0[4], a1[4], b1[4];
        a_block(L, patch, lane & 15, 4 * g, q, lane, a0, b0);
        a_block(L, patch, 16 + (lane & 15), 16 + 4 * g, q, lane, a1, b1);
        BlkScan S0, S1; blk_scan(a0, b0, lane, S0); blk_scan(a1, b1, lane, S1);
        if (lane < 16) slots[((it & 1) * 8 + w) * 16 + c] = (f32x2){S0.WA * S1.WA, S1.WA * S0.WB + S1.WB};
        __syncthreads();
        float hin = hrun, hw = 0.f;
#pragma unroll
        for (int ww = 0; ww < 8; ++ww) { const f32x2 s = slots[((it & 1) * 8 + ww) * 16 + c]; if (ww == w) hw = hin; hin = s.x * hin + s.y; }
        hrun = hin;
        const float hg0 = S0.EA * hw + S0.EB, hw1 = S0.WA * hw + S0.WB, hg1 = S1.EA * hw1 + S1.EB;
#pragma unroll
        for (int r = 0; r < 4; ++r) { const float h = S0.Ac[r] * hg0 + S0.Bc[r];
            ((GAS unsigned short*)Yb)[(unsigned)((tb + 4 * g + r) * YC + och)] = f2bf(h * bf1(gav[r])); }
#pragma unroll
        for (int r = 0; r < 4; ++r) { const float h = S1.Ac[r] * hg1 + S1.Bc[r];
            ((GAS unsigned short*)Yb)[(unsigned)((tb + 16 + 4 * g + r) * YC + och)] = f2bf(h * bf1(gav[4 + r]));
            if (r == 3 && it == 7 && w == 7 && g == 3) F.out[O_PH + (size_t)(layer * 8 + b) * 512 + och] = h; }
    }
}
__device__ __forceinline__ void a_sample_task(Frame& F, int layer, int task, const bf16* Z, bf16* Y) {
    const int blk = task >> 5, n = (task >> 2) & 7, q = task & 3, lane = opqv(F.lane), c = lane & 15, g = lane >> 4, och = 64 * n + 16 * q + c, s0 = 4 * blk;
    ALane L; a_setup(F, layer, n, q, L);
    LAS unsigned char* patch = F.lds + RING_OFF + F.wave * PATCH_BYTES;
#pragma unroll
    for (int k = 0; k < 4; ++k) { const int ci = lane + 64 * k; if (ci < 224) { const int pr = ci >> 3, cc = ci & 7, sq = pr / 7, tau = pr - 7 * sq - 3, seq = s0 + sq; v4u v;
            if (tau < 0) { const GAS f32x4* sp = (const GAS f32x4*)(F.in[I_SRGC] + ((size_t)(layer * 128 + seq) * 3 + (tau + 3)) * 512 + 64 * n + 8 * cc); const f32x4 f0 = sp[0], f1 = sp[1];
                v = (v4u){pk2(f0.x, f0.y), pk2(f0.z, f0.w), pk2(f1.x, f1.y), pk2(f1.z, f1.w)}; }
            else v = *(const GAS v4u*)(Z + (size_t)(MP + 4 * seq + tau) * ZC + 64 * n + 8 * cc);
            *(LAS v4u*)(patch + pr * PATCH_STRIDE + 16 * cc) = v; } }
    asm volatile("" ::: "memory");
    float a[4], bb[4];
    a_block(L, patch, 7 * ((lane & 15) >> 2) + (lane & 3), 7 * g, q, lane, a, bb);
    const int seq = s0 + g;
    float h = F.in[I_SH][(size_t)(layer * 128 + seq) * 512 + och];
#pragma unroll
    for (int r = 0; r < 4; ++r) { h = a[r] * h + bb[r]; const size_t row = (size_t)(MP + 4 * seq + r);
        *(GAS unsigned short*)(Y + row * YC + och) = f2bf(h * bf1(*(const GAS unsigned short*)(Z + row * ZC + 512 + och))); }
    F.out[O_SH + (size_t)(layer * 128 + seq) * 512 + och] = h;
}

__device__ __forceinline__ void ln_silu_row(const LAS float* xr, const float* g, const float* b, bf16* dst, int lane) {
    const f32x4 v0 = *(const LAS f32x4*)(xr + 4 * lane), v1 = *(const LAS f32x4*)(xr + 256 + 4 * lane);
    const float s = (v0.x + v0.y) + (v0.z + v0.w) + (v1.x + v1.y) + (v1.z + v1.w);
    const float mean = wave_sum(s, lane) * (1.f / 512.f);
    const f32x4 d0 = v0 - mean, d1 = v1 - mean;
    const float s2 = (d0.x * d0.x + d0.y * d0.y) + (d0.z * d0.z + d0.w * d0.w) + (d1.x * d1.x + d1.y * d1.y) + (d1.z * d1.z + d1.w * d1.w);
    const float rstd = __builtin_amdgcn_rsqf(wave_sum(s2, lane) * (1.f / 512.f) + LN_EPS);
    const f32x4 g0 = *(const GAS f32x4*)(g + 4 * lane), g1 = *(const GAS f32x4*)(g + 256 + 4 * lane), b0 = *(const GAS f32x4*)(b + 4 * lane), b1 = *(const GAS f32x4*)(b + 256 + 4 * lane);
    f32x4 y0 = d0 * rstd * g0 + b0, y1 = d1 * rstd * g1 + b1;
#pragma unroll
    for (int i = 0; i < 4; ++i) { y0[i] = y0[i] * pg8::sigmoidf_fast(y0[i]); y1[i] = y1[i] * pg8::sigmoidf_fast(y1[i]); }
    *(GAS v2u*)(dst + 4 * lane) = (v2u){pk2(y0.x, y0.y), pk2(y0.z, y0.w)}; *(GAS v2u*)(dst + 256 + 4 * lane) = (v2u){pk2(y1.x, y1.y), pk2(y1.z, y1.w)};
}
__device__ __forceinline__ void ln_silu_rows4(const LAS float* xr, int rstride, const float* g, const float* b, bf16* dst, size_t dstride, int lane) {
    f32x4 v0[4], v1[4]; float s[4], s2[4];
#pragma unroll
    for (int k = 0; k < 4; ++k) { v0[k] = *(const LAS f32x4*)(xr + k * rstride + 4 * lane); v1[k] = *(const LAS f32x4*)(xr + k * rstride + 256 + 4 * lane);
        s[k] = (v0[k].x + v0[k].y) + (v0[k].z + v0[k].w) + (v1[k].x + v1[k].y) + (v1[k].z + v1[k].w); }
#pragma unroll
    for (int o = 1; o < 64; o <<= 1) {
#pragma unroll
        for (int k = 0; k < 4; ++k) s[k] += shfl_idx(s[k], lane ^ o); }
#pragma unroll
    for (int k = 0; k < 4; ++k) { const float mean = s[k] * (1.f / 512.f); v0[k] = v0[k] - mean; v1[k] = v1[k] - mean;
        s2[k] = (v0[k].x * v0[k].x + v0[k].y * v0[k].y) + (v0[k].z * v0[k].z + v0[k].w * v0[k].w) + (v1[k].x * v1[k].x + v1[k].y * v1[k].y) + (v1[k].z * v1[k].z + v1[k].w * v1[k].w); }
#pragma unroll
    for (int o = 1; o < 64; o <<= 1) {
#pragma unroll
        for (int k = 0; k < 4; ++k) s2[k] += shfl_idx(s2[k], lane ^ o); }
    const f32x4 g0 = *(const GAS f32x4*)(g + 4 * lane), g1 = *(const GAS f32x4*)(g + 256 + 4 * lane), b0 = *(const GAS f32x4*)(b + 4 * lane), b1 = *(const GAS f32x4*)(b + 256 + 4 * lane);
#pragma unroll
    for (int k = 0; k < 4; ++k) { const float rstd = __builtin_amdgcn_rsqf(s2[k] * (1.f / 512.f) + LN_EPS);
        f32x4 y0 = v0[k] * rstd * g0 + b0, y1 = v1[k] * rstd * g1 + b1;
#pragma unroll
        for (int i = 0; i < 4; ++i) { y0[i] = y0[i] * pg8::sigmoidf_fast(y0[i]); y1[i] = y1[i] * pg8::sigmoidf_fast(y1[i]); }
        bf16* d = dst + (size_t)k * dstride;
        *(GAS v2u*)(d + 4 * lane) = (v2u){pk2(y0.x, y0.y), pk2(y0.z, y0.w)}; *(GAS v2u*)(d + 256 + 4 * lane) = (v2u){pk2(y1.x, y1.y), pk2(y1.z, y1.w)}; }
}
__device__ __forceinline__ void b_prompt_item(Frame& F, int layer, int item, const bf16* Z, bf16* Y) {
    const int tidl = opqv(F.tid), b = item >> 5, t0 = 64 * (item & 31), p = tidl & 255, hh = tidl >> 8, ts = t0 + 32 * hh;
    const GAS unsigned* Zu = (const GAS unsigned*)(Z + (size_t)b * SEQ * ZC) + 512 + p;
    unsigned raw[62];
#pragma unroll
    for (int i = 0; i < 62; ++i) { const int t = ts - 30 + i; raw[i] = t >= 0 ? Zu[(size_t)t * (ZC / 2)] : 0u; }
    const float* cw = F.in[I_CFW] + (size_t)layer * 31 * 512 + 2 * p;
    f32x2 wj[31];
#pragma unroll
    for (int j = 0; j < 31; ++j) wj[j] = *(const GAS f32x2*)(cw + j * 512);
    const f32x2 bias = *(const GAS f32x2*)(F.in[I_CFB] + layer * 512 + 2 * p);
    f32x2 in[62];
#pragma unroll
    for (int i = 0; i < 62; ++i) in[i] = (f32x2){bflo(raw[i]), bfhi(raw[i])};
    LAS float* obuf = (LAS float*)(F.lds + RING_OFF);
#pragma unroll
    for (int i = 0; i < 32; ++i) { f32x2 o = bias;
#pragma unroll
        for (int j = 0; j < 31; ++j) o += wj[j] * in[i + j];
        *(LAS f32x2*)(obuf + (32 * hh + i) * 512 + 2 * p) = o; }
    __syncthreads();
    const float* lg = F.in[I_CFG] + layer * 512; const float* lb = F.in[I_CFBB] + layer * 512;
#pragma unroll 1
    for (int r = 8 * F.wave; r < 8 * F.wave + 8; r += 4) ln_silu_rows4(obuf + r * 512, 512, lg, lb, Y + (size_t)(b * SEQ + t0 + r) * YC + 512, YC, F.lane);
}
__device__ __forceinline__ void cd_prompt_item(Frame& F, int layer, int item, const bf16* Z, bf16* Y) {
    const int tidl = opqv(F.tid), b = item >> 5, t0 = 64 * (item & 31), p = tidl & 255, hh = tidl >> 8;
    const bf16* Zb = Z + (size_t)b * SEQ * ZC;
    LAS unsigned* cbuf = (LAS unsigned*)(F.lds + RING_OFF);
    { v4u tmp[10];
#pragma unroll
      for (int k = 0; k < 10; ++k) { const int ci = tidl + 512 * k, pr = ci >> 6, cc = ci & 63, t = t0 - 15 + pr;
          tmp[k] = (ci < 79 * 64 && t >= 0) ? *(const GAS v4u*)(Zb + (size_t)t * ZC + 1536 + 8 * cc) : (v4u){0u, 0u, 0u, 0u}; }
#pragma unroll
      for (int k = 0; k < 10; ++k) { const int ci = tidl + 512 * k, pr = ci >> 6, cc = ci & 63; if (ci < 79 * 64) *(LAS v4u*)(cbuf + pr * 256 + 4 * cc) = tmp[k]; } }
    const int ts = t0 + 32 * hh;
    unsigned uu[34], dd[32];
#pragma unroll
    for (int i = 0; i < 34; ++i) { const int t = ts - 2 + i; uu[i] = t >= 0 ? ((const GAS unsigned*)(Zb + (size_t)t * ZC))[1280 + p] : 0u; }
#pragma unroll
    for (int i = 0; i < 32; ++i) dd[i] = ((const GAS unsigned*)(Zb + (size_t)(ts + i) * ZC))[1024 + p];
    const f32x2 w0 = ((const GAS f32x2*)(F.in[I_SCW] + (size_t)(layer * 3 + 0) * 512))[p], w1 = ((const GAS f32x2*)(F.in[I_SCW] + (size_t)(layer * 3 + 1) * 512))[p],
                w2 = ((const GAS f32x2*)(F.in[I_SCW] + (size_t)(layer * 3 + 2) * 512))[p];
    __syncthreads();
    const int w = 2 << (p >> 6), rr0 = 15 + 32 * hh;
    f32x2 s = (f32x2){0.f, 0.f};
    for (int j = 0; j < w; ++j) { const unsigned v = cbuf[(rr0 - j) * 256 + p]; s += (f32x2){bflo(v), bfhi(v)}; }
    GAS unsigned* Yu = (GAS unsigned*)(Y + (size_t)(b * SEQ + ts) * YC) + p;
#pragma unroll
    for (int i = 0; i < 32; ++i) { const int t = ts + i, rr = rr0 + i;
        const unsigned cur = cbuf[rr * 256 + p]; const f32x2 cf = (f32x2){bflo(cur), bfhi(cur)};
        if (i > 0) { const unsigned old = cbuf[(rr - w) * 256 + p]; s += cf - (f32x2){bflo(old), bfhi(old)}; }
        const float ic = __builtin_amdgcn_rcpf((float)(t + 1 < w ? t + 1 : w));
        const f32x2 mm = s * ic - cf;
        Yu[(size_t)i * 1024 + 512] = pk2(mm.x, mm.y);
        const f32x2 cv = w0 * (f32x2){bflo(uu[i]), bfhi(uu[i])} + w1 * (f32x2){bflo(uu[i + 1]), bfhi(uu[i + 1])} + w2 * (f32x2){bflo(uu[i + 2]), bfhi(uu[i + 2])};
        const f32x2 yd = (f32x2){bflo(dd[i]), bfhi(dd[i])} * cv;
        Yu[(size_t)i * 1024 + 768] = pk2(yd.x, yd.y); }
}
__device__ __forceinline__ void s_sample_item(Frame& F, int layer, int s, const bf16* Z, bf16* Y) {
    const int ch = opqv(F.tid); const size_t ls = (size_t)layer * 128 + s;
    const bf16* Zr = Z + (size_t)(MP + 4 * s) * ZC; bf16* Yr = Y + (size_t)(MP + 4 * s) * YC;
    LAS float* obuf = (LAS float*)(F.lds + RING_OFF);
    float in[34], wv[31], pb[19], u[6], dbv[4];
#pragma unroll
    for (int j = 0; j < 30; ++j) in[j] = (F.in[I_SCF] + (ls * 30 + j) * 512)[ch];
#pragma unroll
    for (int j = 0; j < 15; ++j) pb[j] = (F.in[I_SPOOL] + (ls * 15 + j) * 512)[ch];
    u[0] = (F.in[I_SSC] + (ls * 2 + 0) * 512)[ch]; u[1] = (F.in[I_SSC] + (ls * 2 + 1) * 512)[ch];
#pragma unroll
    for (int r = 0; r < 4; ++r) { in[30 + r] = bf1((Zr + (size_t)r * ZC + 1024)[ch]); pb[15 + r] = bf1((Zr + (size_t)r * ZC + 1536)[ch]); u[2 + r] = bf1((Zr + (size_t)r * ZC + 2560)[ch]); dbv[r] = bf1((Zr + (size_t)r * ZC + 2048)[ch]); }
#pragma unroll
    for (int j = 0; j < 31; ++j) wv[j] = (F.in[I_CFW] + ((size_t)layer * 31 + j) * 512)[ch];
    const float bias = (F.in[I_CFB] + layer * 512)[ch];
    const float w0 = (F.in[I_SCW] + (size_t)(layer * 3 + 0) * 512)[ch], w1 = (F.in[I_SCW] + (size_t)(layer * 3 + 1) * 512)[ch], w2 = (F.in[I_SCW] + (size_t)(layer * 3 + 2) * 512)[ch];
    asm volatile("" ::: "memory");
#pragma unroll
    for (int j = 0; j < 26; ++j) (F.out + O_SCF + (ls * 30 + j) * 512)[ch] = in[j + 4];
#pragma unroll
    for (int r = 0; r < 4; ++r) { float o = bias;
#pragma unroll
        for (int j = 0; j < 31; ++j) o += wv[j] * in[r + j];
        obuf[r * 512 + ch] = o; }
#pragma unroll
    for (int j = 0; j < 11; ++j) (F.out + O_SPOOL + (ls * 15 + j) * 512)[ch] = pb[j + 4];
    const int gsel = ch >> 7;
#pragma unroll
    for (int r = 0; r < 4; ++r) { const int k = 15 + r;
        const float s2 = pb[k] + pb[k - 1], s4 = s2 + pb[k - 2] + pb[k - 3], s8 = s4 + (pb[k - 4] + pb[k - 5]) + (pb[k - 6] + pb[k - 7]);
        float s16 = s8;
#pragma unroll
        for (int j = 8; j < 16; ++j) s16 += pb[k - j];
        const float mv = (gsel == 0 ? s2 * 0.5f : gsel == 1 ? s4 * 0.25f : gsel == 2 ? s8 * 0.125f : s16 * 0.0625f) - pb[k];
        (Yr + (size_t)r * YC + 1024)[ch] = f2bf(mv); }
#pragma unroll
    for (int r = 0; r < 4; ++r) (Yr + (size_t)r * YC + 1536)[ch] = f2bf(dbv[r] * (w0 * u[r] + w1 * u[r + 1] + w2 * u[r + 2]));
    __syncthreads();
    if (F.wave < 4) ln_silu_row(obuf + F.wave * 512, F.in[I_CFG] + layer * 512, F.in[I_CFBB] + layer * 512, Yr + (size_t)F.wave * YC + 512, F.lane);
}

struct Args { const float* in[31]; float* out; unsigned char* ws; int ph_lo, ph_hi; };
__global__ void __launch_bounds__(NWAVES * 64, 2) hybrid_fwd(Args args) {
    extern __shared__ __attribute__((aligned(16))) unsigned char lds[];
    Frame F;
    F.lds = (LAS unsigned char*)lds;
    F.MISC = (volatile LAS unsigned*)(F.lds + MISC_OFF);
    const int wave0 = __builtin_amdgcn_readfirstlane((int)threadIdx.x >> 6);
    F.lane = lane_now(); F.wave = wave0; F.tid = F.wave * 64 + F.lane;
    F.G = gridDim.x; F.bid = blockIdx.x;
    F.ws = args.ws; F.out = args.out; F.ctl = (gu32*)(args.ws + WS_CTL);
    F.in = args.in;
    for (int u = F.tid; u < (LDS_BYTES - LDSCTL_OFF) / 4; u += NWAVES * 64) ((LAS unsigned*)(F.lds + LDSCTL_OFF))[u] = 0u;
    __syncthreads();
    XcdBarrier bar; bar.bar = (unsigned*)(F.ctl + CW_BAR); bar.x = 0; bar.st = nullptr;
    if (!MK_SPLIT) bar = xcd_barrier_post((unsigned*)(F.ctl + CW_BAR), F.MISC + 8);
    const int lo = args.ph_lo, hi = args.ph_hi;
#define IN(k) (lo <= (k) && (k) < hi)
#define REFRESH() do { F.lane = lane_now(); F.wave = opqs(wave0); F.tid = F.wave * 64 + F.lane; F.bid = opqs((int)blockIdx.x); } while (0)
#define SEAM(k) do { if (IN(k) && IN((k) + 1)) xcd_barrier(bar); } while (0)
    bf16* WA = (bf16*)(F.ws + WS_WA); bf16* XB = (bf16*)(F.ws + WS_XB); bf16* Y = (bf16*)(F.ws + WS_Y); bf16* Zm = (bf16*)(F.ws + WS_ZG); _Float16* Gb = (_Float16*)(F.ws + WS_ZG);
    bf16* Hb = (bf16*)(F.ws + WS_ZG); bf16* MB = (bf16*)F.out;
 bf16* Bt3 = (bf16*)(F.ws + WS_BT3); bf16* Bt4 = (bf16*)(F.ws + WS_BT4); bf16* Bt5 = (bf16*)(F.ws + WS_BT5); bf16* Bt6 = (bf16*)(F.ws + WS_BT6);

    if (IN(0)) { REFRESH(); convert_matrix<RM_WIN>(F, F.in[I_WIN], DM, INC, WA, DM, 0, 0, F.bid * NWAVES + F.wave, F.G * NWAVES); REFRESH(); x_to_bf16(F, XB, F.ctl + CW_P0); }
    SEAM(0);

    const bool fast = F.G == 256;
    for (int l = 0; l < 2; ++l) {
        const int pb = 1 + 9 * l;
        if (IN(pb + 0)) for (int rep = 0; rep < NREP(0); ++rep) { if (rep) xcd_barrier(bar);
            if (fast && l == 1 && rep == 0) { REFRESH();
                ln_rows(F, F.out, F.out, F.in[I_LN2G], F.in[I_LN2B], XB, F.out + (size_t)MP * DM, (const float*)(F.ws + WS_SLAB), 11, 32); publish_ready(F, F.ctl + CW_RDY + 64 * 1); }
            pg8::Gemm g{XB, WA, DM, DM, XB}; pg8::UnitOrder S; S.init(pg8::SK_PLAIN, 4096, DM, F.G, F.bid, 0); pg8::EpiMix E{Zm, F.out, l};
            if (fast && l == 1) { S.ready = (const unsigned*)(F.ctl + CW_RDY + 64 * 1); S.need = (unsigned)F.G; }
            pg8::gemm_phase<pg8::EpiMix, pg8::UnitOrder, true>(F.lds + RING_OFF, g, S, E, wave0);
            if (F.G == 256 && F.bid >= 32 && F.bid < 64 && rep + 1 == NREP(0)) {
                pg8::Gemm g2{XB, WA + (size_t)4096 * DM, DM, DM, XB}; pg8::UnitOrder S2; S2.init(pg8::SK_PLAIN, 4096, DM, 32, F.bid - 32, 0, false, true); pg8::EpiGate E2{Gb};
                if (fast && l == 1) { REFRESH(); wait_ready(F, F.ctl + CW_RDY + 64 * 1, (unsigned)F.G); }
                pg8::gemm_phase<pg8::EpiGate, pg8::UnitOrder, true>(F.lds + RING_OFF, g2, S2, E2, wave0); }
            if (F.G == 256 && F.bid >= 64 && rep + 1 == NREP(0)) {
                REFRESH(); const int gw = (F.bid - 64) * NWAVES + F.wave, NGW = 192 * NWAVES; const float* wbr = F.in[I_WBR] + (size_t)l * 4 * 512 * 1024;
                convert_matrix<RM_ID>(F, wbr, 512, 1024, Bt3, 2048, 0, 0, gw, NGW, 0);
                convert_matrix<RM_ID>(F, wbr + (size_t)512 * 1024, 512, 1024, Bt3, 2048, 512, 0, gw, NGW, 256);
                convert_matrix<RM_ID>(F, wbr + (size_t)3 * 512 * 1024, 512, 1024, Bt3, 2048, 1536, 0, gw, NGW, 512);
                convert_matrix<RM_ID>(F, F.in[I_WOUT] + (size_t)l * DM * DM, DM, DM, Bt4, DM, 0, 0, gw, NGW, 768);
                REFRESH(); compose_pool(F, l, Bt3, gw, NGW, 1280); } }
        SEAM(pb + 0);
        if (IN(pb + 1)) for (int rep = 0; rep < NREP(1); ++rep) { if (rep) xcd_barrier(bar);
            __syncthreads(); REFRESH();
            for (int r2 = 0; r2 < NREP2(0); ++r2) for (int it = F.bid; it < 256; it += F.G) { a_prompt_item(F, l, it, Zm, Y); __syncthreads(); }
            REFRESH();
            for (int r2 = 0; r2 < NREP2(1); ++r2) for (int it = (F.bid + 128) % F.G; it < 128; it += F.G) a_sample_task(F, l, 8 * it + F.wave, Zm, Y);
            __syncthreads(); REFRESH();
            const bool rebal = false, gemm_wg = false;
            for (int r2 = 0; r2 < NREP2(2); ++r2) { if (!gemm_wg) for (int it = F.bid; it < 256; it += F.G) { b_prompt_item(F, l, it, Zm, Y); __syncthreads(); }
                if (rebal && F.bid >= 160 && F.bid < 192) { b_prompt_item(F, l, F.bid - 32, Zm, Y); __syncthreads(); } }
            REFRESH();
            for (int r2 = 0; r2 < NREP2(3); ++r2) { if (!gemm_wg) for (int it = F.bid; it < 256; it += F.G) { cd_prompt_item(F, l, it, Zm, Y); __syncthreads(); }
                if (rebal && F.bid >= 192 && F.bid < 224) { cd_prompt_item(F, l, F.bid - 64, Zm, Y); __syncthreads(); } }
            REFRESH();
            for (int r2 = 0; r2 < NREP2(4); ++r2) for (int it = F.bid; it < 128; it += F.G) { s_sample_item(F, l, it, Zm, Y); __syncthreads(); }
            REFRESH();
            const float* wbr = F.in[I_WBR] + (size_t)l * 4 * 512 * 1024;
            if (F.G != 256) { const int gw = F.bid * NWAVES + F.wave, NGW = F.G * NWAVES;
                convert_matrix<RM_ID>(F, wbr, 512, 1024, Bt3, 2048, 0, 0, gw, NGW); convert_matrix<RM_ID>(F, wbr + (size_t)512 * 1024, 512, 1024, Bt3, 2048, 512, 0, gw, NGW);
                convert_matrix<RM_ID>(F, wbr + (size_t)3 * 512 * 1024, 512, 1024, Bt3, 2048, 1536, 0, gw, NGW); convert_matrix<RM_ID>(F, F.in[I_WOUT] + (size_t)l * DM * DM, DM, DM, Bt4, DM, 0, 0, gw, NGW);
                REFRESH(); compose_pool(F, l, Bt3, gw, NGW); }
        }
        SEAM(pb + 1);
        if (IN(pb + 2)) for (int rep = 0; rep < NREP(2); ++rep) { if (rep) xcd_barrier(bar); pg8::Gemm g{XB, WA + (size_t)4096 * DM, DM, DM, XB}; pg8::UnitOrder S; S.init(pg8::SK_PLAIN, 4096, DM, F.G, F.bid, 0, true, F.G != 256); pg8::EpiGate E{Gb};
            pg8::gemm_phase<pg8::EpiGate, pg8::UnitOrder, true>(F.lds + RING_OFF, g, S, E, wave0); }
        SEAM(pb + 2);
        if (IN(pb + 3)) for (int rep = 0; rep < NREP(3); ++rep) { if (rep) xcd_barrier(bar); pg8::Gemm g{Y, Bt3, 2048, 2048, Y}; pg8::UnitOrder S; S.init(pg8::SK_P3, DM, 2048, F.G, F.bid, 0); pg8::EpiMerge E{Gb, MB, (bf16*)(F.ws + WS_MB4S)};
            if (fast) { S.remap = true; S.doneP = (unsigned*)(F.ctl + CW_DN + 64 * (2 * l)); S.doneS = (unsigned*)(F.ctl + CW_DN + 64 * (2 * l + 1)); }
            pg8::gemm_phase<pg8::EpiMerge, pg8::UnitOrder, true>(F.lds + RING_OFF, g, S, E, wave0);
            if (F.G == 256 && (F.bid & 63) >= 8 && rep + 1 == NREP(3)) {
                REFRESH(); const int gw = ((F.bid >> 6) * 56 + (F.bid & 63) - 8) * NWAVES + F.wave, NGW = 224 * NWAVES;
                convert_matrix<RM_GU>(F, F.in[I_WG] + (size_t)l * DM * FF, DM, FF, Bt5, DM, 0, 0, gw, NGW, 0);
                convert_matrix<RM_GU>(F, F.in[I_WU] + (size_t)l * DM * FF, DM, FF, Bt5, DM, 0, 128, gw, NGW, 1408); } }
        if (!fast) SEAM(pb + 3);
        if (IN(pb + 4)) for (int rep = 0; rep < 1; ++rep) { pg8::Gemm g{MB, Bt4, DM, DM, (const bf16*)(F.ws + WS_MB4S)}; pg8::UnitOrder S; S.init(pg8::SK_P4, DM, DM, F.G, F.bid, 0);
            if (fast) { S.remap = true; S.ready = (const unsigned*)(F.ctl + CW_DN + 64 * (2 * l + 1)); S.need = 32u; REFRESH(); wait_ready(F, F.ctl + CW_DN + 64 * (2 * l), 256u); }
            pg8::EpiRes E{l == 0 ? F.in[I_XP] : nullptr, l == 0 ? nullptr : XB, nullptr, XB, F.in[I_LN1G] + l * DM, F.in[I_LN1B] + l * DM, (float*)(F.ws + WS_SLAB),
                          pg8::PanelStats{(unsigned*)(F.ws + WS_XCH + (size_t)(2 * l) * 512 * 1024), (unsigned*)(F.ctl + CW_SEAM + (2 * l) * SEAM_BANK)}, F.lds + XLDS_OFF, wave0};
            pg8::gemm_phase<pg8::EpiRes, pg8::UnitOrder, true>(F.lds + RING_OFF, g, S, E, wave0);
}
        SEAM(pb + 4);
        if (IN(pb + 5) && !fast) for (int rep = 0; rep < NREP(5); ++rep) { if (rep) xcd_barrier(bar);
            REFRESH();
            ln_rows(F, F.out, rep + 1 < NREP(5) ? (float*)(F.ws + WS_Y) : F.out, F.in[I_LN1G] + l * DM, F.in[I_LN1B] + l * DM, rep + 1 < NREP(5) ? nullptr : XB, l == 0 ? F.in[I_XS] : F.out + (size_t)MP * DM, (const float*)(F.ws + WS_SLAB), 16);
            REFRESH();
            if (F.G != 256) { const int gw = F.bid * NWAVES + F.wave, NGW = F.G * NWAVES;
                convert_matrix<RM_GU>(F, F.in[I_WG] + (size_t)l * DM * FF, DM, FF, Bt5, DM, 0, 0, gw, NGW); convert_matrix<RM_GU>(F, F.in[I_WU] + (size_t)l * DM * FF, DM, FF, Bt5, DM, 0, 128, gw, NGW);
                convert_matrix<RM_ID>(F, F.in[I_WD] + (size_t)l * FF * DM, FF, DM, Bt6, FF, 0, 0, gw, NGW); }
        }
        if (!fast) SEAM(pb + 5);
        if (IN(pb + 6)) for (int rep = 0; rep < NREP(6); ++rep) { if (rep) xcd_barrier(bar);
            if (fast && rep == 0) { REFRESH();
                ln_rows(F, F.out, F.out, F.in[I_LN1G] + l * DM, F.in[I_LN1B] + l * DM, XB, l == 0 ? F.in[I_XS] : F.out + (size_t)MP * DM, (const float*)(F.ws + WS_SLAB), 16, 172); publish_ready(F, F.ctl + CW_RDY + 64 * (2 * l)); }
            pg8::Gemm g{XB, Bt5, DM, DM, XB}; pg8::UnitOrder S; S.init(pg8::SK_PLAIN, 2 * FF, DM, F.G, F.bid, 0); pg8::EpiSwi E{Hb};
            if (fast) { S.ready = (const unsigned*)(F.ctl + CW_RDY + 64 * (2 * l)); S.need = (unsigned)F.G; }
            pg8::gemm_phase<pg8::EpiSwi, pg8::UnitOrder, true>(F.lds + RING_OFF, g, S, E, wave0);
            if (F.G == 256 && F.bid >= 172 && rep + 1 == NREP(6)) {
                REFRESH(); const int gw = (F.bid - 172) * NWAVES + F.wave, NGW = 84 * NWAVES;
                convert_matrix<RM_ID>(F, F.in[I_WD] + (size_t)l * FF * DM, FF, DM, Bt6, FF, 0, 0, gw, NGW, 0);
            } }
        SEAM(pb + 6);
        if (IN(pb + 7)) for (int rep = 0; rep < 1; ++rep) { pg8::Gemm g{Hb, Bt6, FF, FF, Hb}; pg8::UnitOrder S; S.init(pg8::SK_P6, DM, FF, F.G, F.bid, 0); pg8::EpiRes E{nullptr, XB, l == 1 ? F.out : nullptr, l == 0 ? XB : nullptr, F.in[I_LN2G] + l * DM, F.in[I_LN2B] + l * DM, (float*)(F.ws + WS_SLAB),
                          pg8::PanelStats{(unsigned*)(F.ws + WS_XCH + (size_t)(2 * l + 1) * 512 * 1024), (unsigned*)(F.ctl + CW_SEAM + (2 * l + 1) * SEAM_BANK)}, F.lds + XLDS_OFF, wave0};
            pg8::gemm_phase<pg8::EpiRes, pg8::UnitOrder, true>(F.lds + RING_OFF, g, S, E, wave0);
            if (F.G == 256 && F.bid >= 88 && l == 0) {
                REFRESH(); convert_matrix<RM_WIN>(F, F.in[I_WIN] + (size_t)DM * INC, DM, INC, WA, DM, 0, 0, (F.bid - 88) * NWAVES + F.wave, 168 * NWAVES); } }
        SEAM(pb + 7);
        if (IN(pb + 8) && !(fast && l == 0)) for (int rep = 0; rep < NREP(8); ++rep) { if (rep) xcd_barrier(bar);
            REFRESH();
            ln_rows(F, F.out, rep + 1 < NREP(8) ? (float*)(F.ws + WS_Y) : F.out, F.in[I_LN2G] + l * DM, F.in[I_LN2B] + l * DM, (l == 0 && rep + 1 == NREP(8)) ? XB : nullptr, F.out + (size_t)MP * DM, (const float*)(F.ws + WS_SLAB), 11);
            REFRESH();
            if (l == 0 && F.G != 256) convert_matrix<RM_WIN>(F, F.in[I_WIN] + (size_t)DM * INC, DM, INC, WA, DM, 0, 0, F.bid * NWAVES + F.wave, F.G * NWAVES);
        }
        if (l == 0 && !fast) SEAM(pb + 8);
    }
#undef IN
#undef SEAM
#undef REFRESH
}

extern "C" void kernel_launch(void* const* d_in, const int* in_sizes, int n_in, void* d_out, int out_size, void* d_ws, size_t ws_size, hipStream_t stream) {
    static int grid = 0;
    if (grid == 0) {
        if (n_in != 31 || out_size != (int)O_END || ws_size < WS_END) { fprintf(stderr, "kernel_launch: unexpected sizes n_in %d out %d ws %zu\n", n_in, out_size, ws_size); grid = -1; return; }
        int dev = 0, cus = 0, per_cu = 0;
        if (hipGetDevice(&dev) != hipSuccess || hipDeviceGetAttribute(&cus, hipDeviceAttributeMultiprocessorCount, dev) != hipSuccess) { grid = -1; return; }
        if (hipFuncSetAttribute((const void*)hybrid_fwd, hipFuncAttributeMaxDynamicSharedMemorySize, LDS_BYTES) != hipSuccess) { fprintf(stderr, "kernel_launch: hipFuncSetAttribute failed\n"); grid = -1; return; }
        if (hipOccupancyMaxActiveBlocksPerMultiprocessor(&per_cu, (const void*)hybrid_fwd, NWAVES * 64, LDS_BYTES) != hipSuccess || per_cu < 1)
            fprintf(stderr, "kernel_launch: occupancy query reports %d workgroups per CU\n", per_cu);
        (void)hipGetLastError();
        grid = cus;
    }
    if (grid < 0) return;
    if (hipMemsetAsync((char*)d_ws + WS_CTL, 0, CTL_ZERO_BYTES, stream) != hipSuccess) { fprintf(stderr, "kernel_launch: memset failed\n"); return; }
    Args a{};
    for (int i = 0; i < 31; ++i) a.in[i] = (const float*)d_in[i];
    a.out = (float*)d_out; a.ws = (unsigned char*)d_ws;
#if MK_SPLIT
    for (int ph = 0; ph < NPHASE; ++ph) { a.ph_lo = ph; a.ph_hi = ph + 1; hipLaunchKernelGGL(hybrid_fwd, dim3(grid), dim3(NWAVES * 64), LDS_BYTES, stream, a); }
#else
    a.ph_lo = 0; a.ph_hi = NPHASE;
    hipLaunchKernelGGL(hybrid_fwd, dim3(grid), dim3(NWAVES * 64), LDS_BYTES, stream, a);
#endif
}
```

Before: 1.661 ms.

## Replace grid seams with hierarchical per-XCD counters and restructure epilogue stores

Replaces several grid-wide seams in the persistent fused kernel with per-XCD sub-counters that roll up into a top counter, readiness waits on subsets of blocks, and group barriers when all blocks agree on XCD mapping. It reorders the branch work items so prompt and sample work overlap differently. It also changes epilogue layouts to 8-wide contiguous stores, uses permlane16 swaps to widen the gate stores, adds write-through stores for the merge, batches loads ahead of the math with scheduling barriers, and widens the pool-compose inner loop. Together these are meant to cut synchronisation stalls and improve memory access granularity, but the many relaxed fences and remapped work splits raise the risk of ordering bugs.

```diff
diff --git a/kernel.hip b/kernel.hip
--- a/kernel.hip
+++ b/kernel.hip
@@ -46,7 +46,7 @@
 
 enum { SK_PLAIN = 0, SK_P3 = 1, SK_P4 = 2, SK_P6 = 3 };
 struct UnitOrder {
-    int kind, nN, nwgP, nS, ntP, G, c; long offA_s; const unsigned* ready = nullptr; unsigned need = 0; unsigned* doneP = nullptr; unsigned* doneS = nullptr; bool remap = false;
+    int kind, nN, nwgP, nS, ntP, G, c; long offA_s; const unsigned* ready = nullptr; unsigned need = 0; unsigned* subP = nullptr; unsigned* topP = nullptr; unsigned* doneS = nullptr; unsigned nlocP = 0; int lastP = 0; bool fenceS = false; bool remap = false;
     __device__ __forceinline__ void init(int kind_, int N_, int K_, int G_, int c_, long offA_s_, bool prompt = true, bool sample = true) { kind = kind_; nN = N_ / BM; nwgP = prompt ? 64 * nN : 0; ntP = K_ / BK; G = G_; c = c_; offA_s = offA_s_;
         nS = !sample ? 0 : kind_ == SK_PLAIN ? 2 * nN : kind_ == SK_P3 ? 32 : kind_ == SK_P4 ? 128 : 88; }
     __device__ __forceinline__ bool next(int i, Unit& u, const Gemm& g) const {
@@ -74,15 +74,20 @@
             asm volatile("s_waitcnt vmcnt(0)" ::: "memory"); }
         asm volatile("" ::: "memory"); __builtin_amdgcn_s_barrier(); asm volatile("" ::: "memory");
     }
-    __device__ __forceinline__ void unit_done(const Unit& u, int wid) const {
-        if (doneP == nullptr) return;
+    __device__ __forceinline__ void unit_done(const Unit& u, int wid, int ui) const {
+        if (topP == nullptr) return;
+        if (u.pm < 64 && ui != lastP) return;
         asm volatile("s_waitcnt vmcnt(0)" ::: "memory"); __builtin_amdgcn_s_barrier(); asm volatile("" ::: "memory");
-        if (wid == 0) { if (lane_now() == 0) { __builtin_amdgcn_fence(__ATOMIC_RELEASE, "agent"); asm volatile("s_waitcnt vmcnt(0)" ::: "memory");
-            __hip_atomic_fetch_add(u.pm < 64 ? doneP : doneS, 1u, __ATOMIC_RELAXED, __HIP_MEMORY_SCOPE_AGENT); } }
+        if (wid == 0) { if (lane_now() == 0) {
+            if (u.pm < 64) { const unsigned old = __hip_atomic_fetch_add(subP, 1u, __ATOMIC_RELAXED, __HIP_MEMORY_SCOPE_AGENT);
+                if (old + 1u == nlocP) { __builtin_amdgcn_fence(__ATOMIC_RELEASE, "agent"); asm volatile("s_waitcnt vmcnt(0)" ::: "memory"); __hip_atomic_fetch_add(topP, 1u, __ATOMIC_RELAXED, __HIP_MEMORY_SCOPE_AGENT); } }
+            else { if (fenceS) { __builtin_amdgcn_fence(__ATOMIC_RELEASE, "agent"); asm volatile("s_waitcnt vmcnt(0)" ::: "memory"); }
+                __hip_atomic_fetch_add(doneS, 1u, __ATOMIC_RELAXED, __HIP_MEMORY_SCOPE_AGENT); } } }
     }
 };
 
 __device__ __forceinline__ unsigned cvt_pk_bf16(float lo, float hi) { unsigned r; asm volatile("v_cvt_pk_bf16_f32 %0, %1, %2" : "=v"(r) : "v"(lo), "v"(hi)); return r; }
+template <int OFF> __device__ __forceinline__ void st_wt16(void* p, u32x4 v) { asm volatile("global_store_dwordx4 %0, %1, off offset:%2 sc0 sc1" :: "v"(p), "v"(v), "n"(OFF) : "memory"); }
 __device__ __forceinline__ float sigmoidf_fast(float x) { return __builtin_amdgcn_rcpf(1.0f + __builtin_amdgcn_exp2f(-1.44269504089f * x)); }
 __device__ __forceinline__ float gelu_tanh(float x) { const float t = x * x, y = x * fmaf(t, -0.10294324f, -2.3022082f); return x * __builtin_amdgcn_rcpf(1.0f + __builtin_amdgcn_exp2f(y)); }
 
@@ -168,7 +173,11 @@
                     if (plain) { r0[i] = (_Float16)i0; r1[i] = (_Float16)i1; r2[i] = (_Float16)i2; }
                     else { r0[i] = (_Float16)(d1 * i0); r1[i] = (_Float16)(d2 * i1); r2[i] = (_Float16)(d3 * i2); }
                     g3[i] = (_Float16)i3; }
-                *(f16x4*)(gp) = r0; *(f16x4*)(gp + 1024) = r1; *(f16x4*)(gp + 2048) = r2; *(f16x4*)(gp + 3072) = g3; }
+                u32x2 a0 = __builtin_bit_cast(u32x2, r0), a1 = __builtin_bit_cast(u32x2, r1), a2 = __builtin_bit_cast(u32x2, r2), a3 = __builtin_bit_cast(u32x2, g3);
+                { auto s = __builtin_amdgcn_permlane16_swap(a0.x, a2.x, false, false); a0.x = s[0]; a2.x = s[1]; } { auto s = __builtin_amdgcn_permlane16_swap(a0.y, a2.y, false, false); a0.y = s[0]; a2.y = s[1]; }
+                { auto s = __builtin_amdgcn_permlane16_swap(a1.x, a3.x, false, false); a1.x = s[0]; a3.x = s[1]; } { auto s = __builtin_amdgcn_permlane16_swap(a1.y, a3.y, false, false); a1.y = s[0]; a3.y = s[1]; }
+                _Float16* gq = gp - 4 * (fq & 1) + 2048 * (fq & 1);
+                *(u32x4*)(gq) = (u32x4){a0.x, a0.y, a2.x, a2.y}; *(u32x4*)(gq + 1024) = (u32x4){a1.x, a1.y, a3.x, a3.y}; }
     }
 };
 
@@ -179,13 +188,21 @@
     __device__ __forceinline__ void scale(f32x4 (&acc)[2][2][4][2], const Unit& u, int seg, int wr, int wc) const {
         const int lane_ = lane_now(), fr = lane_ & 15, fq = lane_ >> 4;
         const int row0 = u.pm * BM + wr * 64 + fr, c0 = 1024 * seg + 256 * u.pn + wc * 32 + 8 * fq;
+        f16x8 f[2][4][2];
 #pragma unroll
         for (int ai = 0; ai < 2; ++ai)
 #pragma unroll
             for (int m = 0; m < 4; ++m) { const _Float16* gp = G + (size_t)(row0 + ai * HALF + m * 16) * GC + c0;
 #pragma unroll
-                for (int bj = 0; bj < 2; ++bj) { const f16x8 f = *(const f16x8*)(gp + bj * HALF);
-                    acc[ai][bj][m][0] *= (f32x4){(float)f[0], (float)f[1], (float)f[2], (float)f[3]}; acc[ai][bj][m][1] *= (f32x4){(float)f[4], (float)f[5], (float)f[6], (float)f[7]}; } }
+                for (int bj = 0; bj < 2; ++bj) f[ai][m][bj] = *(const f16x8*)(gp + bj * HALF); }
+        __builtin_amdgcn_sched_barrier(0);
+#pragma unroll
+        for (int ai = 0; ai < 2; ++ai)
+#pragma unroll
+            for (int m = 0; m < 4; ++m)
+#pragma unroll
+                for (int bj = 0; bj < 2; ++bj) { const f16x8 v = f[ai][m][bj];
+                    acc[ai][bj][m][0] *= (f32x4){(float)v[0], (float)v[1], (float)v[2], (float)v[3]}; acc[ai][bj][m][1] *= (f32x4){(float)v[4], (float)v[5], (float)v[6], (float)v[7]}; }
     }
     __device__ __forceinline__ void midk(f32x4 (&acc)[2][2][4][2], const Unit& u, int seg, int wr, int wc, int, int) const { scale(acc, u, seg, wr, wc); }
     __device__ __forceinline__ void operator()(f32x4 (&acc)[2][2][4][2], const Unit& u, int wr, int wc, int, int) const {
@@ -199,7 +216,8 @@
             for (int m = 0; m < 4; ++m) { bf16_t* rowp = O + (size_t)(row0 + ai * HALF + m * 16) * DM + c0;
 #pragma unroll
                 for (int bj = 0; bj < 2; ++bj) { const f32x4 v0 = acc[ai][bj][m][0], v1 = acc[ai][bj][m][1];
-                    u32x4 w; w.x = cvt_pk_bf16(v0[0], v0[1]); w.y = cvt_pk_bf16(v0[2], v0[3]); w.z = cvt_pk_bf16(v1[0], v1[1]); w.w = cvt_pk_bf16(v1[2], v1[3]); *(u32x4*)(rowp + bj * HALF) = w; } }
+                    u32x4 w; w.x = cvt_pk_bf16(v0[0], v0[1]); w.y = cvt_pk_bf16(v0[2], v0[3]); w.z = cvt_pk_bf16(v1[0], v1[1]); w.w = cvt_pk_bf16(v1[2], v1[3]);
+                    if (!u.mode) *(u32x4*)(rowp + bj * HALF) = w; else if (bj == 0) st_wt16<0>(rowp, w); else st_wt16<HALF * 2>(rowp, w); } }
     }
 };
 
@@ -243,7 +261,6 @@
         if (wid == 0) {
             unsigned spins = 0;
             while ((unsigned)__builtin_amdgcn_readfirstlane(__hip_atomic_load(cnt + 64 * u.pm, __ATOMIC_RELAXED, __HIP_MEMORY_SCOPE_AGENT)) < 32u) { __builtin_amdgcn_s_sleep(2); if (++spins > (1u << 20)) break; }
-            __builtin_amdgcn_fence(__ATOMIC_ACQUIRE, "agent");
         }
         asm volatile("s_waitcnt vmcnt(0) lgkmcnt(0)" ::: "memory"); __builtin_amdgcn_s_barrier(); asm volatile("" ::: "memory");
         if (lane < 32) {
@@ -259,21 +276,29 @@
     }
 };
 struct EpiRes {
-    static constexpr bool PERM = false, MIDK = false;
+    static constexpr bool PERM = true, MIDK = false;
     __device__ __forceinline__ void init(f32x4 (&acc)[2][2][4][2], const Unit& u, int wr, int wc) const {
         if (u.mode) { acc_zero(acc); return; }
         const int lane_ = lane_now(), fr = lane_ & 15, fq = lane_ >> 4;
-        const size_t e0 = (size_t)(u.pm * BM + wr * 64 + fr) * DM + 256 * u.pn + wc * 32 + 4 * fq;
+        const size_t e0 = (size_t)(u.pm * BM + wr * 64 + fr) * DM + 256 * u.pn + wc * 32 + 8 * fq;
         if (base16) {
 #pragma unroll
             for (int ai = 0; ai < 2; ++ai)
 #pragma unroll
                 for (int m = 0; m < 4; ++m)
 #pragma unroll
+                    for (int bj = 0; bj < 2; ++bj) { const u32x4 w = *(const u32x4*)(base16 + e0 + (size_t)(ai * HALF + m * 16) * DM + bj * HALF);
+                        acc[ai][bj][m][0] = (f32x4){__uint_as_float(w.x), __uint_as_float(w.y), 0.f, 0.f}; acc[ai][bj][m][1] = (f32x4){__uint_as_float(w.z), __uint_as_float(w.w), 0.f, 0.f}; }
+            __builtin_amdgcn_sched_barrier(0);
+#pragma unroll
+            for (int ai = 0; ai < 2; ++ai)
+#pragma unroll
+                for (int m = 0; m < 4; ++m)
+#pragma unroll
                     for (int bj = 0; bj < 2; ++bj)
 #pragma unroll
-                        for (int n = 0; n < 2; ++n) { const u32x2 w = *(const u32x2*)(base16 + e0 + (size_t)(ai * HALF + m * 16) * DM + bj * HALF + n * 16);
-                            acc[ai][bj][m][n] = (f32x4){__uint_as_float(w.x << 16), __uint_as_float(w.x & 0xffff0000u), __uint_as_float(w.y << 16), __uint_as_float(w.y & 0xffff0000u)} * ALPHA; }
+                        for (int n = 0; n < 2; ++n) { const unsigned wx = __float_as_uint(acc[ai][bj][m][n][0]), wy = __float_as_uint(acc[ai][bj][m][n][1]);
+                            acc[ai][bj][m][n] = (f32x4){__uint_as_float(wx << 16), __uint_as_float(wx & 0xffff0000u), __uint_as_float(wy << 16), __uint_as_float(wy & 0xffff0000u)} * ALPHA; }
             return; }
 #pragma unroll
         for (int ai = 0; ai < 2; ++ai)
@@ -282,13 +307,13 @@
 #pragma unroll
                 for (int bj = 0; bj < 2; ++bj)
 #pragma unroll
-                    for (int n = 0; n < 2; ++n) acc[ai][bj][m][n] = *(const f32x4*)(baseP + e0 + (size_t)(ai * HALF + m * 16) * DM + bj * HALF + n * 16) * ALPHA;
+                    for (int n = 0; n < 2; ++n) acc[ai][bj][m][n] = *(const f32x4*)(baseP + e0 + (size_t)(ai * HALF + m * 16) * DM + bj * HALF + n * 4) * ALPHA;
     }
     const float* baseP; const bf16_t* base16; float* out; bf16_t* xb; const float* lng; const float* lnb; float* slab; PanelStats st; PG8_LAS unsigned char* xlds; int wid;
     __device__ __forceinline__ void midk(f32x4 (&)[2][2][4][2], const Unit&, int, int, int, int, int) const {}
     __device__ __forceinline__ void operator()(f32x4 (&acc)[2][2][4][2], const Unit& u, int wr, int wc, int fr_, int fq_) const {
         const int lane_ = lane_now(), fr = lane_ & 15, fq = lane_ >> 4; (void)fr_; (void)fq_;
-        const int row0 = u.pm * BM + wr * 64 + fr, c0 = 256 * u.pn + wc * 32 + 4 * fq;
+        const int row0 = u.pm * BM + wr * 64 + fr, c0 = 256 * u.pn + wc * 32 + 8 * fq;
         if (u.mode) {
 #pragma unroll
             for (int ai = 0; ai < 2; ++ai)
@@ -297,21 +322,21 @@
 #pragma unroll
                     for (int bj = 0; bj < 2; ++bj)
 #pragma unroll
-                        for (int n = 0; n < 2; ++n) *(f32x4*)(op + bj * HALF + n * 16) = acc[ai][bj][m][n]; }
+                        for (int n = 0; n < 2; ++n) *(f32x4*)(op + bj * HALF + n * 4) = acc[ai][bj][m][n]; }
             return; }
         st.run(acc, u, wr, wc, xlds, wid);
         const PG8_LAS f32x2* S = (const PG8_LAS f32x2*)(xlds + 8192);
 #pragma unroll
-        for (int bj = 0; bj < 2; ++bj)
-#pragma unroll
-            for (int n = 0; n < 2; ++n) { const int cc = c0 + bj * HALF + n * 16; const f32x4 gv = *(const f32x4*)(lng + cc), bv = *(const f32x4*)(lnb + cc);
-#pragma unroll
-                for (int ai = 0; ai < 2; ++ai)
-#pragma unroll
-                    for (int m = 0; m < 4; ++m) { const int r = ai * HALF + wr * 64 + m * 16 + fr; const f32x2 sr = S[r]; const size_t off = (size_t)(u.pm * BM + r) * DM + cc;
-                        const f32x4 o = (acc[ai][bj][m][n] - sr.x) * sr.y * gv + bv; if (out) *(f32x4*)(out + off) = o;
-                        if (xb) { u32x2 w; w.x = cvt_pk_bf16(o[0], o[1]); w.y = cvt_pk_bf16(o[2], o[3]); *(u32x2*)(xb + off) = w; }
-                        if (m & 1) asm volatile("" ::: "memory"); } }
+        for (int bj = 0; bj < 2; ++bj) { const int cc = c0 + bj * HALF;
+            const f32x4 gv0 = *(const f32x4*)(lng + cc), gv1 = *(const f32x4*)(lng + cc + 4), bv0 = *(const f32x4*)(lnb + cc), bv1 = *(const f32x4*)(lnb + cc + 4);
+#pragma unroll
+            for (int ai = 0; ai < 2; ++ai)
+#pragma unroll
+                for (int m = 0; m < 4; ++m) { const int r = ai * HALF + wr * 64 + m * 16 + fr; const f32x2 sr = S[r]; const size_t off = (size_t)(u.pm * BM + r) * DM + cc;
+                    const f32x4 o0 = (acc[ai][bj][m][0] - sr.x) * sr.y * gv0 + bv0, o1 = (acc[ai][bj][m][1] - sr.x) * sr.y * gv1 + bv1;
+                    if (out) { *(f32x4*)(out + off) = o0; *(f32x4*)(out + off + 4) = o1; }
+                    if (xb) { u32x4 w; w.x = cvt_pk_bf16(o0[0], o0[1]); w.y = cvt_pk_bf16(o0[2], o0[3]); w.z = cvt_pk_bf16(o1[0], o1[1]); w.w = cvt_pk_bf16(o1[2], o1[3]); *(u32x4*)(xb + off) = w; }
+                    if (m & 1) asm volatile("" ::: "memory"); } }
     }
 };
 
@@ -394,7 +419,7 @@
         }
         if constexpr (ALIGN_EPI) { if (wr == 0) PG8_BAR; }
         E(acc, cur, wr, wc, 0, 0);
-        S.unit_done(cur, wid);
+        S.unit_done(cur, wid, ui);
         if (!has_next) break;
         cur = nxt; cA = nA; cB = nB; ++ui;
         E.init(acc, cur, wr, wc);
@@ -431,6 +456,9 @@
 static_assert(WS_XB + (size_t)M * DM * 2 <= WS_Y && WS_Y + (size_t)M * YC * 2 <= WS_ZG && WS_ZG + (size_t)M * GC * 2 <= WS_BT3 && WS_SLAB + (size_t)16 * 512 * DM * 4 <= WS_Y + 40 * MiB && WS_Y + 40 * MiB + 4 * 512 * 1024 <= WS_ZG, "ws map");
 static_assert((size_t)M * FF * 2 <= 108 * MiB && WS_BT5 + (size_t)2 * FF * DM * 2 <= WS_MB4S && WS_MB4S + 4 * MiB <= WS_XB && WS_BT6 + (size_t)DM * FF * 2 <= WS_BT3, "ws map 2");
 constexpr int CW_DN = 12288 + 64 * 8;
+constexpr int CW_XID = 57344;
+constexpr int CW_GRP = 66560;
+constexpr int CW_DA = 49152;
 constexpr int CW_P0 = 65536;
 constexpr int CW_RDY = 12288;
 constexpr int CW_TMO = 0, CW_CODE = 1, CW_BAR = 4096, CW_SEAM = 16384, SEAM_BANK = 8192;
@@ -507,8 +535,8 @@
             const unsigned tg = og / nx;
             if (og + 1u == (tg + 1u) * nx) xb_add(&bar[XB_TOPGEN], 1u);
             else XB_SPIN(xb_ld(&bar[XB_TOPGEN]) == tg, bar);
+            xb_add(&bar[XB_XGEN(b.x)], 1u);
             __builtin_amdgcn_fence(__ATOMIC_ACQUIRE, "agent");
-            xb_add(&bar[XB_XGEN(b.x)], 1u);
             asm volatile("s_waitcnt vmcnt(0)" ::: "memory");
         } else {
             XB_SPIN(xb_ld(&bar[XB_XGEN(b.x)]) == gen, bar);
@@ -591,12 +619,12 @@
         for (int i = 0; i < 8; ++i) acc[i] = (f32x2){0.f, 0.f};
         const float* wrow = Wb2 + (size_t)(128 * g) * 1024 + d0;
 #pragma unroll 1
-        for (int e0 = 0; e0 < 128; e0 += 8) {
-            f32x2 wv[8];
-#pragma unroll
-            for (int k = 0; k < 8; ++k) wv[k] = *(const GAS f32x2*)(wrow + (size_t)(e0 + k) * 1024);
-#pragma unroll
-            for (int k = 0; k < 8; ++k) { const f32x4 p0 = *(const LAS f32x4*)(Pl + (e0 + k) * 8), p1 = *(const LAS f32x4*)(Pl + (e0 + k) * 8 + 4);
+        for (int e0 = 0; e0 < 128; e0 += 32) {
+            f32x2 wv[32];
+#pragma unroll
+            for (int k = 0; k < 32; ++k) wv[k] = *(const GAS f32x2*)(wrow + (size_t)(e0 + k) * 1024);
+#pragma unroll
+            for (int k = 0; k < 32; ++k) { const f32x4 p0 = *(const LAS f32x4*)(Pl + (e0 + k) * 8), p1 = *(const LAS f32x4*)(Pl + (e0 + k) * 8 + 4);
 #pragma unroll
                 for (int i = 0; i < 4; ++i) { acc[i] += wv[k] * p0[i]; acc[4 + i] += wv[k] * p1[i]; } }
         }
@@ -970,6 +998,7 @@
     __syncthreads();
     XcdBarrier bar; bar.bar = (unsigned*)(F.ctl + CW_BAR); bar.x = 0; bar.st = nullptr;
     if (!MK_SPLIT) bar = xcd_barrier_post((unsigned*)(F.ctl + CW_BAR), F.MISC + 8);
+    if (!MK_SPLIT && threadIdx.x == 0) __hip_atomic_store((unsigned*)(F.ctl + CW_XID + blockIdx.x), bar.x + 1u, __ATOMIC_RELAXED, __HIP_MEMORY_SCOPE_AGENT);
     const int lo = args.ph_lo, hi = args.ph_hi;
 #define IN(k) (lo <= (k) && (k) < hi)
 #define REFRESH() do { F.lane = lane_now(); F.wave = opqs(wave0); F.tid = F.wave * 64 + F.lane; F.bid = opqs((int)blockIdx.x); } while (0)
@@ -981,18 +1010,22 @@
     if (IN(0)) { REFRESH(); convert_matrix<RM_WIN>(F, F.in[I_WIN], DM, INC, WA, DM, 0, 0, F.bid * NWAVES + F.wave, F.G * NWAVES); REFRESH(); x_to_bf16(F, XB, F.ctl + CW_P0); }
     SEAM(0);
 
+    if (F.G == 256 && !MK_SPLIT) { if (threadIdx.x < 256) { const unsigned a = xb_ld((unsigned*)(F.ctl + CW_XID + threadIdx.x)), b = xb_ld((unsigned*)(F.ctl + CW_XID + (threadIdx.x & 63))); if (a != b || a == 0u) F.MISC[40] = 1u; } __syncthreads(); }
+    const bool sameX = F.G == 256 && !MK_SPLIT && F.MISC[40] == 0u;
     const bool fast = F.G == 256;
     for (int l = 0; l < 2; ++l) {
         const int pb = 1 + 9 * l;
         if (IN(pb + 0)) for (int rep = 0; rep < NREP(0); ++rep) { if (rep) xcd_barrier(bar);
-            if (fast && l == 1 && rep == 0) { REFRESH();
+            if (fast && l == 1 && rep == 0 && F.bid >= 32 && F.bid < 96) { REFRESH();
                 ln_rows(F, F.out, F.out, F.in[I_LN2G], F.in[I_LN2B], XB, F.out + (size_t)MP * DM, (const float*)(F.ws + WS_SLAB), 11, 32); publish_ready(F, F.ctl + CW_RDY + 64 * 1); }
             pg8::Gemm g{XB, WA, DM, DM, XB}; pg8::UnitOrder S; S.init(pg8::SK_PLAIN, 4096, DM, F.G, F.bid, 0); pg8::EpiMix E{Zm, F.out, l};
-            if (fast && l == 1) { S.ready = (const unsigned*)(F.ctl + CW_RDY + 64 * 1); S.need = (unsigned)F.G; }
+            if (fast && l == 1) { S.ready = (const unsigned*)(F.ctl + CW_RDY + 64 * 1); S.need = 64u; }
+            if (fast) { S.subP = (unsigned*)(F.ctl + CW_DA + 1280 * l + 64 * bar.x); S.topP = (unsigned*)(F.ctl + CW_DA + 1280 * l + 64 * 16); S.doneS = (unsigned*)(F.ctl + CW_DA + 1280 * l + 64 * 17); S.nlocP = bar.st[0]; S.lastP = 3; S.fenceS = true; }
             pg8::gemm_phase<pg8::EpiMix, pg8::UnitOrder, true>(F.lds + RING_OFF, g, S, E, wave0);
             if (F.G == 256 && F.bid >= 32 && F.bid < 64 && rep + 1 == NREP(0)) {
                 pg8::Gemm g2{XB, WA + (size_t)4096 * DM, DM, DM, XB}; pg8::UnitOrder S2; S2.init(pg8::SK_PLAIN, 4096, DM, 32, F.bid - 32, 0, false, true); pg8::EpiGate E2{Gb};
-                if (fast && l == 1) { REFRESH(); wait_ready(F, F.ctl + CW_RDY + 64 * 1, (unsigned)F.G); }
+                if (fast) { S2.topP = (unsigned*)(F.ctl + CW_DA + 1280 * l + 64 * 16); S2.doneS = (unsigned*)(F.ctl + CW_DA + 1280 * l + 64 * 17); S2.fenceS = true; }
+                if (fast && l == 1) { REFRESH(); wait_ready(F, F.ctl + CW_RDY + 64 * 1, 64u); }
                 pg8::gemm_phase<pg8::EpiGate, pg8::UnitOrder, true>(F.lds + RING_OFF, g2, S2, E2, wave0); }
             if (F.G == 256 && F.bid >= 64 && rep + 1 == NREP(0)) {
                 REFRESH(); const int gw = (F.bid - 64) * NWAVES + F.wave, NGW = 192 * NWAVES; const float* wbr = F.in[I_WBR] + (size_t)l * 4 * 512 * 1024;
@@ -1001,21 +1034,24 @@
                 convert_matrix<RM_ID>(F, wbr + (size_t)3 * 512 * 1024, 512, 1024, Bt3, 2048, 1536, 0, gw, NGW, 512);
                 convert_matrix<RM_ID>(F, F.in[I_WOUT] + (size_t)l * DM * DM, DM, DM, Bt4, DM, 0, 0, gw, NGW, 768);
                 REFRESH(); compose_pool(F, l, Bt3, gw, NGW, 1280); } }
-        SEAM(pb + 0);
+        if (!fast) SEAM(pb + 0);
         if (IN(pb + 1)) for (int rep = 0; rep < NREP(1); ++rep) { if (rep) xcd_barrier(bar);
             __syncthreads(); REFRESH();
+            if (fast) wait_ready(F, F.ctl + CW_DA + 1280 * l + 64 * 16, bar.st[1]);
+            REFRESH();
             for (int r2 = 0; r2 < NREP2(0); ++r2) for (int it = F.bid; it < 256; it += F.G) { a_prompt_item(F, l, it, Zm, Y); __syncthreads(); }
+            REFRESH();
+            for (int r2 = 0; r2 < NREP2(2); ++r2) for (int it = F.bid; it < 256; it += F.G) { b_prompt_item(F, l, it, Zm, Y); __syncthreads(); }
+            REFRESH();
+            { const int cd0 = !fast ? F.bid : F.bid < 64 ? 256 : F.bid < 128 ? F.bid - 64 : F.bid, cd1 = (fast && F.bid >= 64 && F.bid < 128) ? F.bid + 1 : 256, cds = !fast ? F.G : F.bid < 128 ? 64 : 256;
+              for (int r2 = 0; r2 < NREP2(3); ++r2) for (int it = cd0; it < cd1; it += cds) { cd_prompt_item(F, l, it, Zm, Y); __syncthreads(); } }
+            REFRESH();
+            if (fast && (F.bid < 64 || F.bid >= 128)) wait_ready(F, F.ctl + CW_DA + 1280 * l + 64 * 17, 64u);
             REFRESH();
             for (int r2 = 0; r2 < NREP2(1); ++r2) for (int it = (F.bid + 128) % F.G; it < 128; it += F.G) a_sample_task(F, l, 8 * it + F.wave, Zm, Y);
             __syncthreads(); REFRESH();
-            const bool rebal = false, gemm_wg = false;
-            for (int r2 = 0; r2 < NREP2(2); ++r2) { if (!gemm_wg) for (int it = F.bid; it < 256; it += F.G) { b_prompt_item(F, l, it, Zm, Y); __syncthreads(); }
-                if (rebal && F.bid >= 160 && F.bid < 192) { b_prompt_item(F, l, F.bid - 32, Zm, Y); __syncthreads(); } }
-            REFRESH();
-            for (int r2 = 0; r2 < NREP2(3); ++r2) { if (!gemm_wg) for (int it = F.bid; it < 256; it += F.G) { cd_prompt_item(F, l, it, Zm, Y); __syncthreads(); }
-                if (rebal && F.bid >= 192 && F.bid < 224) { cd_prompt_item(F, l, F.bid - 64, Zm, Y); __syncthreads(); } }
-            REFRESH();
-            for (int r2 = 0; r2 < NREP2(4); ++r2) for (int it = F.bid; it < 128; it += F.G) { s_sample_item(F, l, it, Zm, Y); __syncthreads(); }
+            { const int s0 = !fast ? F.bid : F.bid < 64 ? F.bid : (F.bid >= 128 && F.bid < 192) ? F.bid - 64 : 128;
+              for (int r2 = 0; r2 < NREP2(4); ++r2) for (int it = s0; it < 128; it += F.G) { s_sample_item(F, l, it, Zm, Y); __syncthreads(); } }
             REFRESH();
             const float* wbr = F.in[I_WBR] + (size_t)l * 4 * 512 * 1024;
             if (F.G != 256) { const int gw = F.bid * NWAVES + F.wave, NGW = F.G * NWAVES;
@@ -1026,17 +1062,23 @@
         SEAM(pb + 1);
         if (IN(pb + 2)) for (int rep = 0; rep < NREP(2); ++rep) { if (rep) xcd_barrier(bar); pg8::Gemm g{XB, WA + (size_t)4096 * DM, DM, DM, XB}; pg8::UnitOrder S; S.init(pg8::SK_PLAIN, 4096, DM, F.G, F.bid, 0, true, F.G != 256); pg8::EpiGate E{Gb};
             pg8::gemm_phase<pg8::EpiGate, pg8::UnitOrder, true>(F.lds + RING_OFF, g, S, E, wave0); }
-        SEAM(pb + 2);
+        if (sameX && IN(pb + 2) && IN(pb + 3)) {
+            VM_WAIT(); __syncthreads();
+            if (threadIdx.x == 0) { (void)xb_add((unsigned*)(F.ctl + CW_GRP + 4224 * l + 64 * 64), 1u); (void)xb_add((unsigned*)(F.ctl + CW_GRP + 4224 * l + 64 * (blockIdx.x & 63)), 1u); }
+            REFRESH(); wait_ready(F, F.ctl + CW_GRP + 4224 * l + 64 * (F.bid & 63), 4u); }
+        else SEAM(pb + 2);
         if (IN(pb + 3)) for (int rep = 0; rep < NREP(3); ++rep) { if (rep) xcd_barrier(bar); pg8::Gemm g{Y, Bt3, 2048, 2048, Y}; pg8::UnitOrder S; S.init(pg8::SK_P3, DM, 2048, F.G, F.bid, 0); pg8::EpiMerge E{Gb, MB, (bf16*)(F.ws + WS_MB4S)};
-            if (fast) { S.remap = true; S.doneP = (unsigned*)(F.ctl + CW_DN + 64 * (2 * l)); S.doneS = (unsigned*)(F.ctl + CW_DN + 64 * (2 * l + 1)); }
+            if (sameX) { S.ready = (const unsigned*)(F.ctl + CW_GRP + 4224 * l + 64 * 64); S.need = 256u; }
+            if (fast) { S.remap = true; S.subP = (unsigned*)(F.ctl + CW_DN + 1280 * l + 64 * bar.x); S.topP = (unsigned*)(F.ctl + CW_DN + 1280 * l + 64 * 16); S.doneS = (unsigned*)(F.ctl + CW_DN + 1280 * l + 64 * 17); S.nlocP = bar.st[0]; }
             pg8::gemm_phase<pg8::EpiMerge, pg8::UnitOrder, true>(F.lds + RING_OFF, g, S, E, wave0);
             if (F.G == 256 && (F.bid & 63) >= 8 && rep + 1 == NREP(3)) {
-                REFRESH(); const int gw = ((F.bid >> 6) * 56 + (F.bid & 63) - 8) * NWAVES + F.wave, NGW = 224 * NWAVES;
+                REFRESH(); if (sameX) { wait_ready(F, F.ctl + CW_GRP + 4224 * l + 64 * 64, 256u); REFRESH(); }
+                const int gw = ((F.bid >> 6) * 56 + (F.bid & 63) - 8) * NWAVES + F.wave, NGW = 224 * NWAVES;
                 convert_matrix<RM_GU>(F, F.in[I_WG] + (size_t)l * DM * FF, DM, FF, Bt5, DM, 0, 0, gw, NGW, 0);
                 convert_matrix<RM_GU>(F, F.in[I_WU] + (size_t)l * DM * FF, DM, FF, Bt5, DM, 0, 128, gw, NGW, 1408); } }
         if (!fast) SEAM(pb + 3);
         if (IN(pb + 4)) for (int rep = 0; rep < 1; ++rep) { pg8::Gemm g{MB, Bt4, DM, DM, (const bf16*)(F.ws + WS_MB4S)}; pg8::UnitOrder S; S.init(pg8::SK_P4, DM, DM, F.G, F.bid, 0);
-            if (fast) { S.remap = true; S.ready = (const unsigned*)(F.ctl + CW_DN + 64 * (2 * l + 1)); S.need = 32u; REFRESH(); wait_ready(F, F.ctl + CW_DN + 64 * (2 * l), 256u); }
+            if (fast) { S.remap = true; S.ready = (const unsigned*)(F.ctl + CW_DN + 1280 * l + 64 * 17); S.need = 32u; REFRESH(); wait_ready(F, F.ctl + CW_DN + 1280 * l + 64 * 16, bar.st[1]); }
             pg8::EpiRes E{l == 0 ? F.in[I_XP] : nullptr, l == 0 ? nullptr : XB, nullptr, XB, F.in[I_LN1G] + l * DM, F.in[I_LN1B] + l * DM, (float*)(F.ws + WS_SLAB),
                           pg8::PanelStats{(unsigned*)(F.ws + WS_XCH + (size_t)(2 * l) * 512 * 1024), (unsigned*)(F.ctl + CW_SEAM + (2 * l) * SEAM_BANK)}, F.lds + XLDS_OFF, wave0};
             pg8::gemm_phase<pg8::EpiRes, pg8::UnitOrder, true>(F.lds + RING_OFF, g, S, E, wave0);
@@ -1052,10 +1094,10 @@
         }
         if (!fast) SEAM(pb + 5);
         if (IN(pb + 6)) for (int rep = 0; rep < NREP(6); ++rep) { if (rep) xcd_barrier(bar);
-            if (fast && rep == 0) { REFRESH();
+            if (fast && rep == 0 && F.bid >= 172 && F.bid < 236) { REFRESH();
                 ln_rows(F, F.out, F.out, F.in[I_LN1G] + l * DM, F.in[I_LN1B] + l * DM, XB, l == 0 ? F.in[I_XS] : F.out + (size_t)MP * DM, (const float*)(F.ws + WS_SLAB), 16, 172); publish_ready(F, F.ctl + CW_RDY + 64 * (2 * l)); }
             pg8::Gemm g{XB, Bt5, DM, DM, XB}; pg8::UnitOrder S; S.init(pg8::SK_PLAIN, 2 * FF, DM, F.G, F.bid, 0); pg8::EpiSwi E{Hb};
-            if (fast) { S.ready = (const unsigned*)(F.ctl + CW_RDY + 64 * (2 * l)); S.need = (unsigned)F.G; }
+            if (fast) { S.ready = (const unsigned*)(F.ctl + CW_RDY + 64 * (2 * l)); S.need = 64u; }
             pg8::gemm_phase<pg8::EpiSwi, pg8::UnitOrder, true>(F.lds + RING_OFF, g, S, E, wave0);
             if (F.G == 256 && F.bid >= 172 && rep + 1 == NREP(6)) {
                 REFRESH(); const int gw = (F.bid - 172) * NWAVES + F.wave, NGW = 84 * NWAVES;
```

Result: faster. 1.520 ms (-8.5%).
